# Kernel optimization log

Hardware: AMD Instinct MI355X
Metric: run time of the kernel (lower is better)

The kernel has to match this reference:

```python
"""Hybrid bidirectional encoder layer (parallel gated branches, Griffin/Hawk-style merge).

Inputs:  x (BATCH, SEQ, D_MODEL) float32, mem (BATCH, N_MEM, D_MODEL) float32, per-layer weights.
Output:  (BATCH, SEQ, D_MODEL).

Per layer:
  h = RMSNorm(x)
  one combined projection h @ w_in -> [NA q,k,v | retention q,k,v,gate | memory-xattn q | 3 branch gates]
  branch A: 2-D neighbourhood attention on the (ROWS x GRID_W) token grid, QK-norm, learned 2-D rel-pos bias
  branch B: bidirectional multi-scale retention (chunkwise recurrent, one scan per direction), group norm, swish gate
  branch C: cross-attention (4 heads, QK-norm) into RMSNorm(mem)
  each branch -> D_MODEL by its own matrix, merged by per-channel sigmoid gates, one output projection, residual add
  then RMSNorm -> squared-ReLU MLP -> residual add
"""
import jax, jax.numpy as jnp
from jax import lax
import numpy as np

D_MODEL = 2048
BATCH = 2
SEQ = 4096
DEPTH = 1

GRID_W = 64
N_MEM = 256

NA_HEADS = 8
NA_HEAD_DIM = 128
NA_MAX_ROWS = 8
NA_COLS = 16

RET_HEADS = 8
RET_QK_DIM = 128
RET_V_DIM = 256
RET_CHUNK = 128
ROPE_BASE = 10000.0

XA_HEADS = 4
XA_HEAD_DIM = 256

D_FF = 4 * D_MODEL
EPS = 1e-6

NA_W = NA_HEADS * NA_HEAD_DIM
RET_QK_W = RET_HEADS * RET_QK_DIM
RET_V_W = RET_HEADS * RET_V_DIM
XA_W = XA_HEADS * XA_HEAD_DIM
IN_SPLITS = (NA_W, NA_W, NA_W, RET_QK_W, RET_QK_W, RET_V_W, RET_V_W, XA_W, D_MODEL, D_MODEL, D_MODEL)
D_IN = sum(IN_SPLITS)


def rmsnorm(x, g):
    xf = x.astype(jnp.float32)
    y = xf * lax.rsqrt(jnp.mean(jnp.square(xf), axis=-1, keepdims=True) + EPS)
    return (y * g.astype(jnp.float32)).astype(x.dtype)


def split_heads(t, n_heads):
    b, s, w = t.shape
    return t.reshape(b, s, n_heads, w // n_heads).transpose(0, 2, 1, 3)


def merge_heads(t):
    b, h, s, d = t.shape
    return t.transpose(0, 2, 1, 3).reshape(b, s, h * d)


def rope(t):
    s, d = t.shape[2], t.shape[3]
    half = d // 2
    inv = jnp.power(jnp.float32(ROPE_BASE), -jnp.arange(half, dtype=jnp.float32) / half)
    ang = jnp.arange(s, dtype=jnp.float32)[:, None] * inv[None, :]
    cos = jnp.cos(ang).astype(t.dtype)
    sin = jnp.sin(ang).astype(t.dtype)
    t1, t2 = t[..., :half], t[..., half:]
    return jnp.concatenate([t1 * cos - t2 * sin, t1 * sin + t2 * cos], axis=-1)


def neighbourhood_attention(q, k, v, rpb):
    b, h, s, dh = q.shape
    rows = s // GRID_W
    kr = min(NA_MAX_ROWS, rows)
    kc = NA_COLS
    r = jnp.arange(rows)
    row_start = jnp.clip(r - kr // 2, 0, rows - kr)
    row_idx = row_start[:, None] + jnp.arange(kr)[None, :]
    c = jnp.arange(GRID_W)
    col_start = jnp.clip(c - kc // 2, 0, GRID_W - kc)
    col_ok = (c[None, :] >= col_start[:, None]) & (c[None, :] < col_start[:, None] + kc)
    qg = q.reshape(b, h, rows, GRID_W, dh)
    kg = k.reshape(b, h, rows, GRID_W, dh)[:, :, row_idx]
    vg = v.reshape(b, h, rows, GRID_W, dh)[:, :, row_idx]
    sc = jnp.einsum('bhrqd,bhrkwd->bhrqkw', qg, kg).astype(jnp.float32)
    dr = row_idx - r[:, None] + (NA_MAX_ROWS - 1)
    dc = jnp.clip(c[None, :] - c[:, None], -(kc - 1), kc - 1) + (kc - 1)
    bias = rpb[:, dr[:, None, :, None], dc[None, :, None, :]].astype(jnp.float32)
    sc = sc + bias[None]
    sc = jnp.where(col_ok[:, None, :], sc, -jnp.inf)
    p = jax.nn.softmax(sc.reshape(b, h, rows, GRID_W, kr * GRID_W), axis=-1)
    p = p.reshape(sc.shape).astype(v.dtype)
    o = jnp.einsum('bhrqkw,bhrkwd->bhrqd', p, vg)
    return o.reshape(b, h, s, dh)


def retention_one_direction(q, k, v, log_g, strict):
    b, h, s, dk = q.shape
    dv = v.shape[-1]
    c = RET_CHUNK
    n = s // c
    dt = q.dtype
    qc = q.reshape(b, h, n, c, dk)
    kc = k.reshape(b, h, n, c, dk)
    vc = v.reshape(b, h, n, c, dv)
    i = jnp.arange(c, dtype=jnp.float32)
    diff = i[:, None] - i[None, :]
    mask = (diff > 0) if strict else (diff >= 0)
    d_intra = jnp.where(mask[None], jnp.exp(log_g[:, None, None] * jnp.maximum(diff, 0.0)[None]), 0.0).astype(dt)
    sc = jnp.einsum('bhnid,bhnjd->bhnij', qc, kc) * d_intra[:, None]
    o_intra = jnp.einsum('bhnij,bhnje->bhnie', sc, vc)
    k_decay = jnp.exp(log_g[:, None] * (c - 1 - i)[None]).astype(dt)
    q_decay = jnp.exp(log_g[:, None] * (i + 1)[None]).astype(dt)
    kv = jnp.einsum('bhncd,bhnce->nbhde', kc * k_decay[:, None, :, None], vc)
    chunk_decay = jnp.exp(log_g * c).astype(dt)[:, None, None]

    def step(state, kv_n):
        return chunk_decay * state + kv_n, state

    _, states = lax.scan(step, jnp.zeros((b, h, dk, dv), kv.dtype), kv)
    o_inter = jnp.einsum('bhncd,nbhde->bhnce', qc * q_decay[:, None, :, None], states)
    return (o_intra + o_inter).reshape(b, h, s, dv)


def head_group_norm(o, g):
    of = o.astype(jnp.float32)
    mu = jnp.mean(of, axis=-1, keepdims=True)
    var = jnp.mean(jnp.square(of - mu), axis=-1, keepdims=True)
    y = (of - mu) * lax.rsqrt(var + EPS)
    return (merge_heads(y) * g.astype(jnp.float32)).astype(o.dtype)


def setup_inputs(seed: int = 0) -> dict:
    key = jax.random.key(seed)
    ks = jax.random.split(key, 24)
    f32 = jnp.float32

    def nrm(k, shape, scale):
        return jax.random.normal(k, shape, f32) * scale

    def gain(k, shape):
        return 1.0 + 0.02 * jax.random.normal(k, shape, f32)

    e = 5.0 + np.arange(RET_HEADS, dtype=np.float32)
    base_logit = jnp.asarray(np.log(np.power(2.0, e) - 1.0).astype(np.float32))
    return {
        'x': nrm(ks[0], (BATCH, SEQ, D_MODEL), 1.0),
        'mem': nrm(ks[1], (BATCH, N_MEM, D_MODEL), 1.0),
        'norm_mix_g': gain(ks[2], (DEPTH, D_MODEL)),
        'w_in': nrm(ks[3], (DEPTH, D_MODEL, D_IN), D_MODEL ** -0.5),
        'na_q_norm_g': gain(ks[4], (DEPTH, NA_HEAD_DIM)),
        'na_k_norm_g': gain(ks[5], (DEPTH, NA_HEAD_DIM)),
        'na_rpb': nrm(ks[6], (DEPTH, NA_HEADS, 2 * NA_MAX_ROWS - 1, 2 * NA_COLS - 1), 0.02),
        'ret_decay_logit_fwd': base_logit[None] + nrm(ks[7], (DEPTH, RET_HEADS), 0.01),
        'ret_decay_logit_bwd': base_logit[None] + nrm(ks[8], (DEPTH, RET_HEADS), 0.01),
        'ret_gn_g': gain(ks[9], (DEPTH, RET_V_W)),
        'mem_norm_g': gain(ks[10], (DEPTH, D_MODEL)),
        'w_mem_kv': nrm(ks[11], (DEPTH, D_MODEL, 2 * XA_W), D_MODEL ** -0.5),
        'xa_q_norm_g': gain(ks[12], (DEPTH, XA_HEAD_DIM)),
        'xa_k_norm_g': gain(ks[13], (DEPTH, XA_HEAD_DIM)),
        'w_br_na': nrm(ks[14], (DEPTH, NA_W, D_MODEL), NA_W ** -0.5),
        'w_br_ret': nrm(ks[15], (DEPTH, RET_V_W, D_MODEL), RET_V_W ** -0.5),
        'w_br_mem': nrm(ks[16], (DEPTH, XA_W, D_MODEL), XA_W ** -0.5),
        'w_out': nrm(ks[17], (DEPTH, D_MODEL, D_MODEL), D_MODEL ** -0.5),
        'norm_ffn_g': gain(ks[18], (DEPTH, D_MODEL)),
        'w_ff1': nrm(ks[19], (DEPTH, D_MODEL, D_FF), D_MODEL ** -0.5),
        'w_ff2': nrm(ks[20], (DEPTH, D_FF, D_MODEL), D_FF ** -0.5),
    }


def reference(x, mem, norm_mix_g, w_in, na_q_norm_g, na_k_norm_g, na_rpb,
              ret_decay_logit_fwd, ret_decay_logit_bwd, ret_gn_g, mem_norm_g, w_mem_kv,
              xa_q_norm_g, xa_k_norm_g, w_br_na, w_br_ret, w_br_mem, w_out,
              norm_ffn_g, w_ff1, w_ff2):
    split_at = [int(v) for v in np.cumsum(IN_SPLITS)[:-1]]
    for l in range(DEPTH):
        h = rmsnorm(x, norm_mix_g[l])
        proj = h @ w_in[l]
        (na_q, na_k, na_v, rq, rk, rv, rg, xq, g_na, g_ret, g_mem) = jnp.split(proj, split_at, axis=-1)

        qa = rmsnorm(split_heads(na_q, NA_HEADS), na_q_norm_g[l]) * (NA_HEAD_DIM ** -0.5)
        ka = rmsnorm(split_heads(na_k, NA_HEADS), na_k_norm_g[l])
        va = split_heads(na_v, NA_HEADS)
        o_na = merge_heads(neighbourhood_attention(qa, ka, va, na_rpb[l]))

        qr = rope(split_heads(rq, RET_HEADS))
        kr = rope(split_heads(rk, RET_HEADS)) * (RET_QK_DIM ** -0.5)
        vr = split_heads(rv, RET_HEADS)
        lg_f = jax.nn.log_sigmoid(ret_decay_logit_fwd[l].astype(jnp.float32))
        lg_b = jax.nn.log_sigmoid(ret_decay_logit_bwd[l].astype(jnp.float32))
        o_f = retention_one_direction(qr, kr, vr, lg_f, False)
        o_b = jnp.flip(retention_one_direction(jnp.flip(qr, 2), jnp.flip(kr, 2), jnp.flip(vr, 2), lg_b, True), 2)
        o_ret = head_group_norm(o_f + o_b, ret_gn_g[l]) * jax.nn.silu(rg)

        mkv = rmsnorm(mem, mem_norm_g[l]) @ w_mem_kv[l]
        mk, mv = jnp.split(mkv, 2, axis=-1)
        qx = rmsnorm(split_heads(xq, XA_HEADS), xa_q_norm_g[l]) * (XA_HEAD_DIM ** -0.5)
        kx = rmsnorm(split_heads(mk, XA_HEADS), xa_k_norm_g[l])
        vx = split_heads(mv, XA_HEADS)
        px = jax.nn.softmax(jnp.einsum('bhsd,bhmd->bhsm', qx, kx).astype(jnp.float32), axis=-1).astype(vx.dtype)
        o_mem = merge_heads(jnp.einsum('bhsm,bhmd->bhsd', px, vx))

        merged = (jax.nn.sigmoid(g_na) * (o_na @ w_br_na[l])
                  + jax.nn.sigmoid(g_ret) * (o_ret @ w_br_ret[l])
                  + jax.nn.sigmoid(g_mem) * (o_mem @ w_br_mem[l]))
        x = x + merged @ w_out[l]

        h2 = rmsnorm(x, norm_ffn_g[l])
        x = x + jnp.square(jax.nn.relu(h2 @ w_ff1[l])) @ w_ff2[l]
    return x
```

## Files before the change

### kernel.hip

```cpp
#include <hip/hip_runtime.h>
#include <cstdio>
#include <cstdint>

namespace pg8 {
#define PG8_LAS __attribute__((address_space(3)))
typedef unsigned short bf16_t;
typedef short bf16x8 __attribute__((ext_vector_type(8)));
typedef float f32x4 __attribute__((ext_vector_type(4)));
typedef float f32x2 __attribute__((ext_vector_type(2)));
typedef unsigned u32x4 __attribute__((ext_vector_type(4)));
typedef unsigned u32x2 __attribute__((ext_vector_type(2)));
constexpr int BM = 256, BK = 64, HALF = 128, HTB = HALF * BK * 2, STAGE_BYTES = 8 * HTB, NXCD = 8, WGM = 8;

__host__ __device__ __forceinline__ int lds_byte(int r, int c) { const int st = (r >> 4) * 2 + (c >> 5), rr = r & 15, cc = c & 31, ob = rr * 64 + cc * 2; return st * 1024 + (ob ^ (((ob >> 9) & 1) << 5)); }
__host__ __device__ __forceinline__ void stage_rc(int b, int& R, int& C) { const int st = b / 1024, sb = b % 1024, swz = sb ^ (((sb >> 9) & 1) << 5); R = (st >> 1) * 16 + swz / 64; C = (st & 1) * 32 + (swz % 64) / 2; }
__host__ __device__ __forceinline__ int perm32(int rho) { const int n = rho >> 4, i = rho & 15; return 8 * (i >> 2) + 4 * n + (i & 3); }

struct Unit { int pm, pn; };
struct Gemm { int lda, ldb, K; };

struct GridOrder {
    int nM, nN, nwg, G, c;
    __device__ void init(int M, int N, int G_, int c_) { nM = M / BM; nN = N / BM; nwg = nM * nN; G = G_; c = c_; }
    __device__ bool next(int i, Unit& u) const {
        const long L = (long)i * G + c; if (L >= nwg) return false;
        int wgid = (int)L; { const int q = nwg / NXCD, r = nwg % NXCD, xcd = wgid % NXCD, off = wgid / NXCD; wgid = (xcd < r ? xcd * (q + 1) : r * (q + 1) + (xcd - r) * q) + off; }
        const int nig = WGM * nN, gid = wgid / nig, fm = gid * WGM, gsz = (nM - fm) < WGM ? (nM - fm) : WGM;
        u.pm = fm + ((wgid % nig) % gsz); u.pn = (wgid % nig) / gsz; return true;
    }
};

__device__ __forceinline__ unsigned cvt_pk_bf16(float lo, float hi) { unsigned r; asm volatile("v_cvt_pk_bf16_f32 %0, %1, %2" : "=v"(r) : "v"(lo), "v"(hi)); return r; }
__device__ __forceinline__ void store8(bf16_t* p, f32x4 v0, f32x4 v1) { u32x4 w; w.x = cvt_pk_bf16(v0[0], v0[1]); w.y = cvt_pk_bf16(v0[2], v0[3]); w.z = cvt_pk_bf16(v1[0], v1[1]); w.w = cvt_pk_bf16(v1[2], v1[3]); *(u32x4*)p = w; }
__device__ __forceinline__ void store4(bf16_t* p, f32x4 v0) { u32x2 w; w.x = cvt_pk_bf16(v0[0], v0[1]); w.y = cvt_pk_bf16(v0[2], v0[3]); *(u32x2*)p = w; }
__device__ __forceinline__ float bf2f(unsigned short h) { return __uint_as_float((unsigned)h << 16); }
__device__ __forceinline__ void load8(const bf16_t* p, f32x4& v0, f32x4& v1) { const u32x4 w = *(const u32x4*)p;
    v0[0] = __uint_as_float(w.x << 16); v0[1] = __uint_as_float(w.x & 0xffff0000u); v0[2] = __uint_as_float(w.y << 16); v0[3] = __uint_as_float(w.y & 0xffff0000u);
    v1[0] = __uint_as_float(w.z << 16); v1[1] = __uint_as_float(w.z & 0xffff0000u); v1[2] = __uint_as_float(w.w << 16); v1[3] = __uint_as_float(w.w & 0xffff0000u); }
__device__ __forceinline__ float fexp2(float x) { return __builtin_amdgcn_exp2f(x); }
__device__ __forceinline__ float frcp(float x) { return __builtin_amdgcn_rcpf(x); }
__device__ __forceinline__ float sigmoidf_(float x) { return frcp(1.f + fexp2(-1.4426950408889634f * x)); }

template <class Epi, class Sched, bool ALIGN_EPI>
__device__ __forceinline__ void gemm_phase(PG8_LAS unsigned char* lds, const Gemm g, const Sched& S, const Epi& E) {
    int tid_ = threadIdx.x; asm volatile("" : "+v"(tid_));
    const int tid = tid_, wid = __builtin_amdgcn_readfirstlane(tid >> 6), lane = tid & 63, wr = wid >> 2, wc = wid & 3, fr = lane & 15, fq = lane >> 4;
    const int K = g.K, nt = K / BK;
    unsigned voffA[2], voffB[2];
#pragma unroll
    for (int i = 0; i < 2; ++i) { int R, C; stage_rc(tid * 16 + i * 8192, R, C); const int Rb = Epi::PERM ? ((R & ~31) + perm32(R & 31)) : R;
        voffA[i] = (unsigned)(R * g.lda + C) * 2u; voffB[i] = (unsigned)(Rb * g.ldb + C) * 2u; }
    const size_t kstep = (size_t)(BK * 2);
    const size_t hstepA = (size_t)HALF * g.lda * 2, hstepB = (size_t)HALF * g.ldb * 2;
    const unsigned ldsw = (unsigned)wid * 1024u;
    const int aoff = lds_byte(wr * 64 + fr, fq * 8), boff = lds_byte(wc * 32 + fr, fq * 8);
#define PG8_SA(b, h) (((b) * 2 + (h)) * HTB)
#define PG8_SB(b, h) ((4 + (b) * 2 + (h)) * HTB)
#define PG8_STAGE(bufoff, gbase, voff) do { _Pragma("unroll") for (int _i = 0; _i < 2; ++_i) \
        __builtin_amdgcn_global_load_lds((const unsigned*)((const char*)(gbase) + (voff)[_i]), (PG8_LAS unsigned*)(lds + (bufoff) + ldsw + _i * 8192), 16, 0, 0); } while (0)
#define PG8_LDA(dst, b, h) do { _Pragma("unroll") for (int m = 0; m < 4; ++m) _Pragma("unroll") for (int k = 0; k < 2; ++k) dst[m][k] = *(const PG8_LAS bf16x8*)(lds + PG8_SA(b, h) + aoff + m * 2048 + k * 1024); } while (0)
#define PG8_LDB(dst, b, h) do { _Pragma("unroll") for (int n = 0; n < 2; ++n) _Pragma("unroll") for (int k = 0; k < 2; ++k) dst[n][k] = *(const PG8_LAS bf16x8*)(lds + PG8_SB(b, h) + boff + n * 2048 + k * 1024); } while (0)
#define PG8_MMA(ai, bj, At, Bt) do { __builtin_amdgcn_s_setprio(1); _Pragma("unroll") for (int m = 0; m < 4; ++m) _Pragma("unroll") for (int n = 0; n < 2; ++n) _Pragma("unroll") for (int k = 0; k < 2; ++k) \
        acc[ai][bj][m][n] = __builtin_amdgcn_mfma_f32_16x16x32_bf16(Bt[n][k], At[m][k], acc[ai][bj][m][n], 0, 0, 0); __builtin_amdgcn_s_setprio(0); } while (0)
#define PG8_WAIT_V(n) asm volatile("s_waitcnt vmcnt(" #n ")" ::: "memory")
#define PG8_WAIT_L(n) asm volatile("s_waitcnt lgkmcnt(" #n ")" ::: "memory")
#define PG8_BAR __builtin_amdgcn_s_barrier()
#define PG8_SCHED __builtin_amdgcn_sched_barrier(0)
    Unit cur, nxt; int ui = 0;
    if (!S.next(0, cur)) return;
    f32x4 acc[2][2][4][2];
#pragma unroll
    for (int a = 0; a < 2; ++a)
#pragma unroll
        for (int b = 0; b < 2; ++b)
#pragma unroll
            for (int m = 0; m < 4; ++m)
#pragma unroll
                for (int n = 0; n < 2; ++n) acc[a][b][m][n] = (f32x4){0.f, 0.f, 0.f, 0.f};
    bf16x8 At[4][2], B0[2][2], B1[2][2];
    const char* cA; const char* cB; S.ptrs(cur, cA, cB);
    PG8_STAGE(PG8_SB(0, 0), cB, voffB); PG8_STAGE(PG8_SB(0, 1), cB + hstepB, voffB); PG8_STAGE(PG8_SA(0, 0), cA, voffA); PG8_STAGE(PG8_SA(0, 1), cA + hstepA, voffA);
    if (wr == 1) PG8_BAR;
    PG8_WAIT_V(2); PG8_BAR;
    PG8_STAGE(PG8_SB(1, 0), cB + kstep, voffB); PG8_STAGE(PG8_SA(1, 0), cA + kstep, voffA); PG8_STAGE(PG8_SB(1, 1), cB + hstepB + kstep, voffB);
    PG8_WAIT_V(6); PG8_BAR;
    for (;;) {
        const bool has_next = S.next(ui + 1, nxt);
        const char* nA = cA; const char* nB = cB; if (has_next) S.ptrs(nxt, nA, nB);
        for (int t = 0; t < nt; t += 2) {
            const bool last = (t == nt - 2);
            const char* a1 = cA + (size_t)(t + 1) * kstep;
            const char* a2 = last ? nA : cA + (size_t)(t + 2) * kstep; const char* b2 = last ? nB : cB + (size_t)(t + 2) * kstep;
            const char* a3 = a2 + kstep; const char* b3 = b2 + kstep;
            PG8_LDB(B0, 0, 0); PG8_LDB(B1, 0, 1); PG8_SCHED; PG8_LDA(At, 0, 0); PG8_STAGE(PG8_SA(1, 1), a1 + hstepA, voffA);
            PG8_WAIT_V(8); PG8_WAIT_L(0); PG8_BAR; PG8_MMA(0, 0, At, B0); PG8_MMA(0, 1, At, B1); PG8_BAR; PG8_SCHED;
            PG8_LDA(At, 0, 1); PG8_STAGE(PG8_SB(0, 0), b2, voffB); PG8_STAGE(PG8_SB(0, 1), b2 + hstepB, voffB); PG8_STAGE(PG8_SA(0, 0), a2, voffA);
            PG8_WAIT_V(8); PG8_WAIT_L(0); PG8_BAR; PG8_MMA(1, 0, At, B0); PG8_MMA(1, 1, At, B1); PG8_BAR; PG8_SCHED;
            PG8_LDB(B0, 1, 0); PG8_LDB(B1, 1, 1); PG8_SCHED; PG8_LDA(At, 1, 0); PG8_STAGE(PG8_SA(0, 1), a2 + hstepA, voffA);
            PG8_WAIT_V(8); PG8_WAIT_L(0); PG8_BAR; PG8_MMA(0, 0, At, B0); PG8_MMA(0, 1, At, B1); PG8_BAR; PG8_SCHED;
            PG8_LDA(At, 1, 1); PG8_STAGE(PG8_SB(1, 0), b3, voffB); PG8_STAGE(PG8_SB(1, 1), b3 + hstepB, voffB); PG8_STAGE(PG8_SA(1, 0), a3, voffA);
            PG8_WAIT_V(8); PG8_WAIT_L(0); PG8_BAR; PG8_MMA(1, 0, At, B0); PG8_MMA(1, 1, At, B1); PG8_BAR; PG8_SCHED;
        }
        if constexpr (ALIGN_EPI) { if (wr == 0) PG8_BAR; }
        if constexpr (!Epi::AFTER_DRAIN) { int fr2 = fr, fq2 = fq; asm volatile("" : "+v"(fr2), "+v"(fq2)); E(acc, cur, wr, wc, fr2, fq2); }
        if (!has_next) break;
#pragma unroll
        for (int a = 0; a < 2; ++a)
#pragma unroll
            for (int b = 0; b < 2; ++b)
#pragma unroll
                for (int m = 0; m < 4; ++m)
#pragma unroll
                    for (int n = 0; n < 2; ++n) acc[a][b][m][n] = (f32x4){0.f, 0.f, 0.f, 0.f};
        cur = nxt; cA = nA; cB = nB; ++ui;
        if constexpr (ALIGN_EPI) { if (wr == 1) PG8_BAR; }
    }
    PG8_WAIT_V(0);
    if constexpr (!ALIGN_EPI) { if (wr == 0) PG8_BAR; }
    PG8_BAR;
    if constexpr (Epi::AFTER_DRAIN) { int fr2 = fr, fq2 = fq; asm volatile("" : "+v"(fr2), "+v"(fq2)); E.fused(acc, cur, wr, wc, fr2, fq2, lds, wid, lane); }
#undef PG8_SA
#undef PG8_SB
#undef PG8_STAGE
#undef PG8_LDA
#undef PG8_LDB
#undef PG8_MMA
#undef PG8_WAIT_V
#undef PG8_WAIT_L
#undef PG8_BAR
#undef PG8_SCHED
}
}

namespace mk {
using pg8::bf16_t; using pg8::f32x4; using pg8::f32x2; using pg8::u32x4; using pg8::u32x2; using pg8::Unit;
constexpr int D = 2048, BATCH = 2, SEQ = 4096, M = BATCH * SEQ, D_IN = 16384, D_FF = 8192, N_MEM = 256;
constexpr float EPS = 1e-6f, LOG2E = 1.4426950408889634f;
constexpr size_t MiB = 1u << 20;
constexpr size_t WS_CTL = 0, CTL_ZERO_BYTES = 1 * MiB;
constexpr size_t WS_COS = 1 * MiB, WS_SIN = 2 * MiB;
constexpr size_t WS_SSQ_NAQ = 3 * MiB, WS_SSQ_NAK = 4 * MiB;
constexpr size_t WS_SSQ_XQ = 5 * MiB, WS_XL = 5 * MiB + 512 * 1024;
constexpr size_t WS_SSQ_X1 = 6 * MiB;
constexpr size_t WS_TAB = 6 * MiB + 512 * 1024;
constexpr int TAB_CS_NAQ = 0, TAB_CS_MK = 128, TAB_L2F = 384, TAB_L2B = 392, TAB_SSQ_MK = 1024;
constexpr size_t WS_MEMN = 8 * MiB, WS_MK = 10 * MiB, WS_MVT = 11 * MiB;
constexpr size_t WS_WIN = 16 * MiB, WS_WFF1 = 80 * MiB, WS_WFF2 = 112 * MiB, WS_WRET = 144 * MiB, WS_WOUT = 152 * MiB, WS_WNA = 160 * MiB, WS_WMEM = 164 * MiB, WS_WMKV = 168 * MiB;
constexpr size_t WS_NAQKV = 176 * MiB, WS_K0 = 224 * MiB, WS_RG = 240 * MiB, WS_XQ = 272 * MiB, WS_GATES = 288 * MiB;
constexpr size_t WS_AR = 384 * MiB, WS_BR = 448 * MiB, WS_END = 512 * MiB;
constexpr size_t WS_KV = WS_WIN;
constexpr size_t WS_ORET = 16 * MiB, WS_OMEM = 48 * MiB;
constexpr size_t WS_MERGED = WS_NAQKV;
constexpr size_t WS_X1B = WS_AR;
constexpr size_t WS_HFF = 176 * MiB;
constexpr size_t DO_HN = 0, DO_KT = 0, DO_XP = 32 * MiB, DO_ONA = 48 * MiB;

struct SchedGrid {
    pg8::GridOrder o; const char* A; const char* B; size_t ta, tb;
    __device__ __forceinline__ bool next(int i, Unit& u) const { return o.next(i, u); }
    __device__ __forceinline__ void ptrs(const Unit& u, const char*& a, const char*& b) const { a = A + (size_t)u.pm * ta; b = B + (size_t)u.pn * tb; }
};
struct SchedProj {
    pg8::GridOrder o; const char* hn_; const char* wt_;
    __device__ __forceinline__ bool next(int i, Unit& u) const { return o.next(i, u); }
    __device__ __forceinline__ void ptrs(const Unit& u, const char*& a, const char*& b) const {
        const char* h = hn_ + (size_t)u.pm * (256u * 2048u * 2u); const char* w = wt_ + (size_t)u.pn * (256u * 2048u * 2u);
        const bool sw = (u.pn >= 20 && u.pn < 28); a = sw ? w : h; b = sw ? h : w; }
};
struct SchedOne { bool has; Unit u; const char* a; const char* b;
    __device__ __forceinline__ bool next(int i, Unit& uu) const { if (i != 0 || !has) return false; uu = u; return true; }
    __device__ __forceinline__ void ptrs(const Unit&, const char*& aa, const char*& bb) const { aa = a; bb = b; }
};

#define MK_ROWS_BEGIN _Pragma("unroll") for (int ai = 0; ai < 2; ++ai) { _Pragma("unroll") for (int m = 0; m < 4; ++m) { const int rl = ai * 128 + wr * 64 + m * 16 + fr;
#define MK_ROWS_END __builtin_amdgcn_sched_barrier(0); } }
__device__ __forceinline__ float sq8(const f32x4& a, const f32x4& b) { return (a[0] * a[0] + a[1] * a[1]) + (a[2] * a[2] + a[3] * a[3]) + (b[0] * b[0] + b[1] * b[1]) + (b[2] * b[2] + b[3] * b[3]); }
__device__ __forceinline__ float red_fq(float s) { s += __shfl_xor(s, 16); s += __shfl_xor(s, 32); return s; }

struct EpiProj {
    static constexpr bool PERM = true, AFTER_DRAIN = false;
    unsigned char* ws;
    __device__ __forceinline__ void operator()(const f32x4 (&acc)[2][2][4][2], const Unit& u, int wr, int wc, int fr, int fq) const {
        bf16_t* const naqkv = (bf16_t*)(ws + WS_NAQKV); bf16_t* const k0 = (bf16_t*)(ws + WS_K0); bf16_t* const rg = (bf16_t*)(ws + WS_RG); bf16_t* const xq = (bf16_t*)(ws + WS_XQ);
        bf16_t* const gates = (bf16_t*)(ws + WS_GATES); bf16_t* const ar = (bf16_t*)(ws + WS_AR); bf16_t* const br = (bf16_t*)(ws + WS_BR);
        float* const ssq_naq = (float*)(ws + WS_SSQ_NAQ); float* const ssq_nak = (float*)(ws + WS_SSQ_NAK); float* const ssq_xq = (float*)(ws + WS_SSQ_XQ);
        const float* const cosT = (const float*)(ws + WS_COS); const float* const sinT = (const float*)(ws + WS_SIN); const float* const tab = (const float*)(ws + WS_TAB);
        const int pn = u.pn, row0 = u.pm * 256, cw = wc * 32 + 8 * fq;
        if (pn < 8) {
            const bool isq = pn < 4; float* ssq = isq ? ssq_naq : ssq_nak; const int hb = isq ? 2 * pn : 2 * (pn - 4);
            f32x4 c0 = (f32x4){1.f, 1.f, 1.f, 1.f}, c1 = c0; if (isq) { c0 = *(const f32x4*)(tab + TAB_CS_NAQ + cw); c1 = *(const f32x4*)(tab + TAB_CS_NAQ + cw + 4); }
            MK_ROWS_BEGIN  const int row = row0 + rl;
#pragma unroll
                for (int bj = 0; bj < 2; ++bj) { const f32x4 v0 = acc[ai][bj][m][0], v1 = acc[ai][bj][m][1]; const float q = red_fq(sq8(v0, v1));
                    if (fq == 0) ssq[(size_t)row * 32 + (hb + bj) * 4 + wc] = q;
                    pg8::store8(naqkv + (size_t)row * 3072 + pn * 256 + bj * 128 + cw, v0 * c0, v1 * c1); }  MK_ROWS_END
        } else if (pn < 12) {
            MK_ROWS_BEGIN  const int row = row0 + rl;
#pragma unroll
                for (int bj = 0; bj < 2; ++bj) pg8::store8(naqkv + (size_t)row * 3072 + pn * 256 + bj * 128 + cw, acc[ai][bj][m][0], acc[ai][bj][m][1]);  MK_ROWS_END
        } else if (pn < 20) {
            const bool isq = pn < 16; const int head = 2 * (pn & 3) + (wc >> 1), i0 = 32 * (wc & 1) + 8 * fq;
            const float l2f = tab[TAB_L2F + head], l2b = tab[TAB_L2B + head];
            MK_ROWS_BEGIN  const int row = row0 + rl, s = row & 4095, b = row >> 12;
                const f32x4 cs0 = *(const f32x4*)(cosT + s * 64 + i0), cs1 = *(const f32x4*)(cosT + s * 64 + i0 + 4), sn0 = *(const f32x4*)(sinT + s * 64 + i0), sn1 = *(const f32x4*)(sinT + s * 64 + i0 + 4);
                const f32x4 a0 = acc[ai][0][m][0], a1 = acc[ai][0][m][1], b0 = acc[ai][1][m][0], b1 = acc[ai][1][m][1];
                const f32x4 lo0 = a0 * cs0 - b0 * sn0, lo1 = a1 * cs1 - b1 * sn1, hi0 = a0 * sn0 + b0 * cs0, hi1 = a1 * sn1 + b1 * cs1;
                if (isq) { const int c = row & 255; const float df = pg8::fexp2(l2f * (float)(c + 1)), db = pg8::fexp2(l2b * (float)(256 - c));
                    bf16_t* d = ar + ((size_t)(b * 8 + head) * 4096 + s) * 512 + 256 + i0;
                    pg8::store8(d, lo0 * df, lo1 * df); pg8::store8(d + 64, hi0 * df, hi1 * df); pg8::store8(d + 128, lo0 * db, lo1 * db); pg8::store8(d + 192, hi0 * db, hi1 * db);
                } else { const float sc = 0.08838834764831845f; bf16_t* d = k0 + (size_t)row * 1024 + head * 128 + i0;
                    pg8::store8(d, lo0 * sc, lo1 * sc); pg8::store8(d + 64, hi0 * sc, hi1 * sc); }  MK_ROWS_END
        } else if (pn < 28) {
            const int hv = pn - 20, b = u.pm >> 4, nc = u.pm & 15;
            bf16_t* base = br + ((size_t)((b * 8 + hv) * 16 + nc) * 256) * 512;
            MK_ROWS_BEGIN
#pragma unroll
                for (int bj = 0; bj < 2; ++bj) pg8::store8(base + (size_t)rl * 512 + bj * 128 + cw, acc[ai][bj][m][0], acc[ai][bj][m][1]);  MK_ROWS_END
        } else if (pn < 36) {
            MK_ROWS_BEGIN  const int row = row0 + rl;
#pragma unroll
                for (int bj = 0; bj < 2; ++bj) { f32x4 v0 = acc[ai][bj][m][0], v1 = acc[ai][bj][m][1];
#pragma unroll
                    for (int e = 0; e < 4; ++e) { v0[e] = v0[e] * pg8::sigmoidf_(v0[e]); v1[e] = v1[e] * pg8::sigmoidf_(v1[e]); }
                    pg8::store8(rg + (size_t)row * 2048 + (pn - 28) * 256 + bj * 128 + cw, v0, v1); }  MK_ROWS_END
        } else if (pn < 40) {
            MK_ROWS_BEGIN  const int row = row0 + rl;
                const float q = red_fq(sq8(acc[ai][0][m][0], acc[ai][0][m][1]) + sq8(acc[ai][1][m][0], acc[ai][1][m][1]));
                if (fq == 0) ssq_xq[(size_t)row * 16 + (pn - 36) * 4 + wc] = q;
#pragma unroll
                for (int bj = 0; bj < 2; ++bj) pg8::store8(xq + (size_t)row * 1024 + (pn - 36) * 256 + bj * 128 + cw, acc[ai][bj][m][0], acc[ai][bj][m][1]);  MK_ROWS_END
        } else {
            MK_ROWS_BEGIN  const int row = row0 + rl;
#pragma unroll
                for (int bj = 0; bj < 2; ++bj) { f32x4 v0 = acc[ai][bj][m][0], v1 = acc[ai][bj][m][1];
#pragma unroll
                    for (int e = 0; e < 4; ++e) { v0[e] = pg8::sigmoidf_(v0[e]); v1[e] = pg8::sigmoidf_(v1[e]); }
                    pg8::store8(gates + (size_t)row * 6144 + (pn - 40) * 256 + bj * 128 + cw, v0, v1); }  MK_ROWS_END
        }
    }
};
struct EpiMKV {
    static constexpr bool PERM = true, AFTER_DRAIN = false;
    bf16_t *mk, *mvt; float* tabw; const float* tab; int mode;
    __device__ __forceinline__ void operator()(const f32x4 (&acc)[2][2][4][2], const Unit& u, int wr, int wc, int fr, int fq) const {
        const int cw = wc * 32 + 8 * fq, row0 = u.pm * 256;
        if (mode == 0) {
            MK_ROWS_BEGIN  const int row = row0 + rl;
                const float q = red_fq(sq8(acc[ai][0][m][0], acc[ai][0][m][1]) + sq8(acc[ai][1][m][0], acc[ai][1][m][1]));
                if (fq == 0) tabw[TAB_SSQ_MK + row * 16 + u.pn * 4 + wc] = q;
#pragma unroll
                for (int bj = 0; bj < 2; ++bj) { const f32x4 c0 = *(const f32x4*)(tab + TAB_CS_MK + bj * 128 + cw), c1 = *(const f32x4*)(tab + TAB_CS_MK + bj * 128 + cw + 4);
                    pg8::store8(mk + (size_t)row * 1024 + u.pn * 256 + bj * 128 + cw, acc[ai][bj][m][0] * c0, acc[ai][bj][m][1] * c1); }  MK_ROWS_END
        } else {
            MK_ROWS_BEGIN  const int row = row0 + rl;
#pragma unroll
                for (int bj = 0; bj < 2; ++bj) pg8::store8(mvt + (size_t)row * 512 + u.pn * 256 + bj * 128 + cw, acc[ai][bj][m][0], acc[ai][bj][m][1]);  MK_ROWS_END
        }
    }
};
struct EpiF32 {
    static constexpr bool PERM = false, AFTER_DRAIN = false;
    float* C;
    __device__ __forceinline__ void operator()(const f32x4 (&acc)[2][2][4][2], const Unit&, int wr, int wc, int fr, int fq) const {
        const int col0 = wc * 32 + 4 * fq;
        MK_ROWS_BEGIN  float* rowp = C + (size_t)rl * 256 + col0;
#pragma unroll
            for (int bj = 0; bj < 2; ++bj)
#pragma unroll
                for (int n = 0; n < 2; ++n) *(f32x4*)(rowp + bj * 128 + n * 16) = acc[ai][bj][m][n];  MK_ROWS_END
    }
};
struct EpiP {
    static constexpr bool PERM = true, AFTER_DRAIN = false;
    bf16_t* P; float l2f, l2b;
    __device__ __forceinline__ void operator()(const f32x4 (&acc)[2][2][4][2], const Unit&, int wr, int wc, int fr, int fq) const {
        const int cw = wc * 32 + 8 * fq;
        MK_ROWS_BEGIN  const int c = rl; const float rowf = -l2f * (float)(c + 1);
#pragma unroll
            for (int bj = 0; bj < 2; ++bj) { f32x4 v[2] = {acc[ai][bj][m][0], acc[ai][bj][m][1]};
#pragma unroll
                for (int n = 0; n < 2; ++n)
#pragma unroll
                    for (int e = 0; e < 4; ++e) { const int cp = bj * 128 + cw + 4 * n + e;
                        const float ex = (c >= cp) ? (-l2f * (float)(cp + 1)) : (l2b * (float)(cp - c) + rowf);
                        v[n][e] *= pg8::fexp2(ex); }
                pg8::store8(P + (size_t)c * 512 + bj * 128 + cw, v[0], v[1]); }  MK_ROWS_END
    }
};
struct EpiGN {
    static constexpr bool PERM = true, AFTER_DRAIN = true;
    bf16_t* oret; const bf16_t* rgv; const float* gn;
    __device__ __forceinline__ void fused(f32x4 (&acc)[2][2][4][2], const Unit&, int wr, int wc, int fr, int fq, PG8_LAS unsigned char* lds, int wid, int lane) const {
        PG8_LAS f32x2* P = (PG8_LAS f32x2*)lds;
        const int cw = wc * 32 + 8 * fq;
        MK_ROWS_BEGIN  float s = 0.f;
#pragma unroll
            for (int bj = 0; bj < 2; ++bj)
#pragma unroll
                for (int n = 0; n < 2; ++n) { const f32x4 x = acc[ai][bj][m][n]; s += (x[0] + x[1]) + (x[2] + x[3]); }
            s = red_fq(s); const float mw = s * (1.0f / 64.0f); float q = 0.f;
#pragma unroll
            for (int bj = 0; bj < 2; ++bj)
#pragma unroll
                for (int n = 0; n < 2; ++n) { const f32x4 d = acc[ai][bj][m][n] - mw; q += (d[0] * d[0] + d[1] * d[1]) + (d[2] * d[2] + d[3] * d[3]); }
            q = red_fq(q);
            if (fq == 0) P[rl * 4 + wc] = (f32x2){mw, q};  MK_ROWS_END
        asm volatile("s_waitcnt lgkmcnt(0)" ::: "memory"); __builtin_amdgcn_s_barrier(); asm volatile("" ::: "memory");
        f32x4 g0[2], g1[2];
#pragma unroll
        for (int bj = 0; bj < 2; ++bj) { g0[bj] = *(const f32x4*)(gn + bj * 128 + cw); g1[bj] = *(const f32x4*)(gn + bj * 128 + cw + 4); }
        MK_ROWS_BEGIN  const f32x2 a = P[rl * 4 + 0], b = P[rl * 4 + 1], c = P[rl * 4 + 2], d = P[rl * 4 + 3];
            const float mt = (a.x + b.x + c.x + d.x) * 0.25f;
            const float da = a.x - mt, db = b.x - mt, dc = c.x - mt, dd = d.x - mt;
            const float m2 = (a.y + b.y) + (c.y + d.y) + 64.0f * ((da * da + db * db) + (dc * dc + dd * dd));
            const float rstd = 1.0f / sqrtf(m2 * (1.0f / 256.0f) + EPS);
#pragma unroll
            for (int bj = 0; bj < 2; ++bj) { f32x4 r0, r1; pg8::load8(rgv + (size_t)rl * 2048 + bj * 128 + cw, r0, r1);
                const f32x4 o0 = (acc[ai][bj][m][0] - mt) * rstd * g0[bj] * r0, o1 = (acc[ai][bj][m][1] - mt) * rstd * g1[bj] * r1;
                pg8::store8(oret + (size_t)rl * 2048 + bj * 128 + cw, o0, o1); }  MK_ROWS_END
        asm volatile("s_waitcnt lgkmcnt(0)" ::: "memory"); __builtin_amdgcn_s_barrier(); asm volatile("" ::: "memory");
    }
};
struct EpiXS {
    static constexpr bool PERM = true, AFTER_DRAIN = false;
    bf16_t* xp; float* xl; const float* ssq_q; const float* ssq_k;
    __device__ __forceinline__ void operator()(const f32x4 (&acc)[2][2][4][2], const Unit&, int wr, int wc, int fr, int fq) const {
        const int cw = wc * 32 + 8 * fq;
        float rk[2][8];
#pragma unroll
        for (int bj = 0; bj < 2; ++bj)
#pragma unroll
            for (int j = 0; j < 8; ++j) { const f32x4 p = *(const f32x4*)(ssq_k + (size_t)(bj * 128 + cw + j) * 16); rk[bj][j] = rsqrtf(((p[0] + p[1]) + (p[2] + p[3])) * (1.0f / 256.0f) + EPS) * LOG2E; }
        MK_ROWS_BEGIN  const f32x4 pq = *(const f32x4*)(ssq_q + (size_t)rl * 16); const float rq = rsqrtf(((pq[0] + pq[1]) + (pq[2] + pq[3])) * (1.0f / 256.0f) + EPS);
            float s = 0.f;
#pragma unroll
            for (int bj = 0; bj < 2; ++bj) { f32x4 v[2] = {acc[ai][bj][m][0], acc[ai][bj][m][1]};
#pragma unroll
                for (int n = 0; n < 2; ++n)
#pragma unroll
                    for (int e = 0; e < 4; ++e) { v[n][e] = pg8::fexp2(v[n][e] * rq * rk[bj][4 * n + e]); s += v[n][e]; }
                pg8::store8(xp + (size_t)rl * 1024 + bj * 128 + cw, v[0], v[1]); }
            s = red_fq(s); if (fq == 0) xl[(size_t)rl * 16 + wc] = s;  MK_ROWS_END
    }
};
struct EpiXO {
    static constexpr bool PERM = true, AFTER_DRAIN = false;
    bf16_t* omem; const float* xl;
    __device__ __forceinline__ void operator()(const f32x4 (&acc)[2][2][4][2], const Unit&, int wr, int wc, int fr, int fq) const {
        const int cw = wc * 32 + 8 * fq;
        MK_ROWS_BEGIN  const f32x4 p = *(const f32x4*)(xl + (size_t)rl * 16); const float il = pg8::frcp((p[0] + p[1]) + (p[2] + p[3]));
#pragma unroll
            for (int bj = 0; bj < 2; ++bj) pg8::store8(omem + (size_t)rl * 1024 + bj * 128 + cw, acc[ai][bj][m][0] * il, acc[ai][bj][m][1] * il);  MK_ROWS_END
    }
};
template <bool FIRST> struct EpiGate {
    static constexpr bool PERM = true, AFTER_DRAIN = false;
    bf16_t* merged; const bf16_t* gate;
    __device__ __forceinline__ void operator()(const f32x4 (&acc)[2][2][4][2], const Unit& u, int wr, int wc, int fr, int fq) const {
        const int cw = wc * 32 + 8 * fq;
        MK_ROWS_BEGIN  const size_t row = (size_t)u.pm * 256 + rl;
#pragma unroll
            for (int bj = 0; bj < 2; ++bj) { const int col = u.pn * 256 + bj * 128 + cw; f32x4 g0, g1; pg8::load8(gate + row * 6144 + col, g0, g1);
                f32x4 v0 = acc[ai][bj][m][0] * g0, v1 = acc[ai][bj][m][1] * g1;
                if (!FIRST) { f32x4 t0, t1; pg8::load8(merged + row * 2048 + col, t0, t1); v0 += t0; v1 += t1; }
                pg8::store8(merged + row * 2048 + col, v0, v1); }  MK_ROWS_END
    }
};
struct EpiWout {
    static constexpr bool PERM = false, AFTER_DRAIN = true;
    const float* x; float* x1; bf16_t* x1b; float* ssq;
    __device__ __forceinline__ void fused(f32x4 (&acc)[2][2][4][2], const Unit& u, int wr, int wc, int fr, int fq, PG8_LAS unsigned char* lds, int wid, int lane) const {
        PG8_LAS float* P = (PG8_LAS float*)lds;
        const int col0 = u.pn * 256 + wc * 32 + 4 * fq;
        MK_ROWS_BEGIN  const size_t off = ((size_t)u.pm * 256 + rl) * 2048 + col0; float q = 0.f;
#pragma unroll
            for (int bj = 0; bj < 2; ++bj)
#pragma unroll
                for (int n = 0; n < 2; ++n) { const f32x4 v = *(const f32x4*)(x + off + bj * 128 + n * 16) + acc[ai][bj][m][n];
                    *(f32x4*)(x1 + off + bj * 128 + n * 16) = v; pg8::store4(x1b + off + bj * 128 + n * 16, v); q += (v[0] * v[0] + v[1] * v[1]) + (v[2] * v[2] + v[3] * v[3]); }
            q = red_fq(q); if (fq == 0) P[rl * 4 + wc] = q;  MK_ROWS_END
        asm volatile("s_waitcnt lgkmcnt(0)" ::: "memory"); __builtin_amdgcn_s_barrier(); asm volatile("" ::: "memory");
        if (threadIdx.x < 256) { const int r = threadIdx.x; const f32x4 p = *(const PG8_LAS f32x4*)(P + r * 4); ssq[((size_t)u.pm * 256 + r) * 8 + u.pn] = (p[0] + p[1]) + (p[2] + p[3]); }
        asm volatile("s_waitcnt lgkmcnt(0)" ::: "memory"); __builtin_amdgcn_s_barrier(); asm volatile("" ::: "memory");
    }
};
struct EpiFF1 {
    static constexpr bool PERM = true, AFTER_DRAIN = false;
    bf16_t* hff; const float* ssq;
    __device__ __forceinline__ void operator()(const f32x4 (&acc)[2][2][4][2], const Unit& u, int wr, int wc, int fr, int fq) const {
        const int cw = wc * 32 + 8 * fq;
        MK_ROWS_BEGIN  const size_t row = (size_t)u.pm * 256 + rl; const f32x4 p0 = *(const f32x4*)(ssq + row * 8), p1 = *(const f32x4*)(ssq + row * 8 + 4);
            const float r = rsqrtf((((p0[0] + p0[1]) + (p0[2] + p0[3])) + ((p1[0] + p1[1]) + (p1[2] + p1[3]))) * (1.0f / 2048.0f) + EPS);
#pragma unroll
            for (int bj = 0; bj < 2; ++bj) { f32x4 v0 = acc[ai][bj][m][0] * r, v1 = acc[ai][bj][m][1] * r;
#pragma unroll
                for (int e = 0; e < 4; ++e) { const float a = fmaxf(v0[e], 0.f), b = fmaxf(v1[e], 0.f); v0[e] = a * a; v1[e] = b * b; }
                pg8::store8(hff + row * 8192 + u.pn * 256 + bj * 128 + cw, v0, v1); }  MK_ROWS_END
    }
};
struct EpiFF2 {
    static constexpr bool PERM = false, AFTER_DRAIN = false;
    float* out;
    __device__ __forceinline__ void operator()(const f32x4 (&acc)[2][2][4][2], const Unit& u, int wr, int wc, int fr, int fq) const {
        const int col0 = u.pn * 256 + wc * 32 + 4 * fq;
        MK_ROWS_BEGIN  const size_t off = ((size_t)u.pm * 256 + rl) * 2048 + col0;
#pragma unroll
            for (int bj = 0; bj < 2; ++bj)
#pragma unroll
                for (int n = 0; n < 2; ++n) { float* p = out + off + bj * 128 + n * 16; *(f32x4*)p = *(const f32x4*)p + acc[ai][bj][m][n]; }  MK_ROWS_END
    }
};
#undef MK_ROWS_BEGIN
#undef MK_ROWS_END
}

namespace na {
using bf16 = unsigned short;
using bf16x8 = __attribute__((ext_vector_type(8))) short;
using s16x4  = __attribute__((ext_vector_type(4))) short;
using f32x16 = __attribute__((ext_vector_type(16))) float;
using f32x4  = __attribute__((ext_vector_type(4))) float;
using u32x4  = __attribute__((ext_vector_type(4))) unsigned;
constexpr int DH = 128, NW = 8, QBLK = 32, KVBLK = 64, LDQ = 3072;
constexpr size_t SHM_V = KVBLK * DH * 2, SHM_K = KVBLK * DH * 2;
constexpr int OFF_RK = 2 * SHM_V + 2 * SHM_K;
constexpr int OFF_BIAS = OFF_RK + 768 * 4;
constexpr int BIAS_PAD = 64, BIAS_N = 64 + 15 * 31 + 79;
constexpr int OFF_LI = OFF_BIAS + ((BIAS_N * 4 + 15) / 16) * 16;
constexpr int NA_LDS_BYTES = OFF_LI + NW * 64 * 4;
#define KSWZ(row, colB) ((row) * 256 + ((colB) ^ (((row) & 7) << 4)))
#define SBAR() __builtin_amdgcn_sched_barrier(0)
__device__ __forceinline__ int crow(int r, int hi) { return (r & 3) + 8 * (r >> 2) + 4 * hi; }
__device__ __forceinline__ unsigned cvtpk(float lo, float hi) { unsigned r; asm volatile("v_cvt_pk_bf16_f32 %0, %1, %2" : "=v"(r) : "v"(lo), "v"(hi)); return r; }

__device__ __forceinline__ void procP(f32x16& p0, f32x16& p1, float& lsum, bool inwin, const float* rk_t  , const float* bias_l  ,
                                      float rqs, int cs, int hi) {
  if (!inwin) { p0 = f32x16{}; p1 = f32x16{}; return; }
#pragma unroll
  for (int g = 0; g < 4; ++g) {
    const f32x4 k0 = *(const f32x4*)(rk_t + 8 * g + 4 * hi), k1 = *(const f32x4*)(rk_t + 32 + 8 * g + 4 * hi);
#pragma unroll
    for (int e = 0; e < 4; ++e) { const int r = 4 * g + e; const int w0 = e + 8 * g + 4 * hi, w1 = w0 + 32;
      const float x0 = fmaf(p0[r], rqs * k0[e], bias_l[w0]), x1 = fmaf(p1[r], rqs * k1[e], bias_l[w1]);
      const float e0 = __builtin_amdgcn_exp2f(x0), e1 = __builtin_amdgcn_exp2f(x1);
      const float v0 = ((unsigned)(w0 - cs) < 16u) ? e0 : 0.f, v1 = ((unsigned)(w1 - cs) < 16u) ? e1 : 0.f;
      p0[r] = v0; p1[r] = v1; lsum += v0 + v1; }
  }
}
__device__ __forceinline__ void packP(const f32x16& p0, const f32x16& p1, bf16x8& pa0, bf16x8& pa1, bf16x8& pa2, bf16x8& pa3) {
#define PK4(P, BASE, OUT) do { unsigned a0 = cvtpk(P[BASE + 0], P[BASE + 1]), a1 = cvtpk(P[BASE + 2], P[BASE + 3]);   \
    unsigned b0 = cvtpk(P[BASE + 4], P[BASE + 5]), b1 = cvtpk(P[BASE + 6], P[BASE + 7]);                              \
    auto r0 = __builtin_amdgcn_permlane32_swap(a0, b0, false, false); auto r1 = __builtin_amdgcn_permlane32_swap(a1, b1, false, false); \
    u32x4 w = {r0[0], r1[0], r0[1], r1[1]}; OUT = *reinterpret_cast<bf16x8*>(&w); } while (0)
  PK4(p0, 0, pa0); PK4(p0, 8, pa1); PK4(p1, 0, pa2); PK4(p1, 8, pa3);
#undef PK4
}
__device__ __forceinline__ void qkt(f32x16& p0, f32x16& p1, const bf16* Ks, const bf16x8* qr, int r32, int hi) {
  p0 = f32x16{}; p1 = f32x16{};
#pragma unroll
  for (int d0 = 0; d0 < 8; ++d0) { int cb = (d0 * 16 + hi * 8) * 2;
    bf16x8 b0 = *reinterpret_cast<const bf16x8*>((const char*)Ks + KSWZ(r32, cb));
    bf16x8 b1 = *reinterpret_cast<const bf16x8*>((const char*)Ks + KSWZ(32 + r32, cb));
    p0 = __builtin_amdgcn_mfma_f32_32x32x16_bf16(b0, qr[d0], p0, 0, 0, 0);
    p1 = __builtin_amdgcn_mfma_f32_32x32x16_bf16(b1, qr[d0], p1, 0, 0, 0); }
}
__device__ __forceinline__ int v_st(int k, int c) { const int kk = (k & ~0xC) | ((k & 4) << 1) | ((k & 8) >> 1); return ((kk >> 3) * 4 + (c >> 5)) * 512 + ((kk & 7) * 32 + (c & 31)) * 2; }
__device__ __forceinline__ int v_rd_base(int lane) { return ((lane & 3) << 3) | (((lane >> 2) & 3) << 6) | (((lane >> 4) & 1) << 5) | (((lane >> 5) & 1) << 8); }
constexpr int v_rd_off(int d0, int ks, int half) { return d0 * 512 + ks * 4096 + half * 2048; }
template <int OFF> __device__ __forceinline__ s16x4 tr_read(int vb) {
  s16x4 r; asm volatile("ds_read_b64_tr_b16 %0, %1 offset:%2" : "=&v"(r) : "v"(vb), "i"(OFF) : "memory"); return r;
}
template <int D0> __device__ __forceinline__ void pv_one(f32x16& od, int vb, bf16x8 pa0, bf16x8 pa1, bf16x8 pa2, bf16x8 pa3) {
  const s16x4 l0 = tr_read<v_rd_off(D0, 0, 0)>(vb), h0 = tr_read<v_rd_off(D0, 0, 1)>(vb), l1 = tr_read<v_rd_off(D0, 1, 0)>(vb), h1 = tr_read<v_rd_off(D0, 1, 1)>(vb);
  const s16x4 l2 = tr_read<v_rd_off(D0, 2, 0)>(vb), h2 = tr_read<v_rd_off(D0, 2, 1)>(vb), l3 = tr_read<v_rd_off(D0, 3, 0)>(vb), h3 = tr_read<v_rd_off(D0, 3, 1)>(vb);
  asm volatile("s_waitcnt lgkmcnt(0)" ::: "memory"); SBAR();
#define PK(L, H) (bf16x8){L[0], L[1], L[2], L[3], H[0], H[1], H[2], H[3]}
  od = __builtin_amdgcn_mfma_f32_32x32x16_bf16(pa0, PK(l0, h0), od, 0, 0, 0);
  od = __builtin_amdgcn_mfma_f32_32x32x16_bf16(pa1, PK(l1, h1), od, 0, 0, 0);
  od = __builtin_amdgcn_mfma_f32_32x32x16_bf16(pa2, PK(l2, h2), od, 0, 0, 0);
  od = __builtin_amdgcn_mfma_f32_32x32x16_bf16(pa3, PK(l3, h3), od, 0, 0, 0);
#undef PK
}
__device__ __forceinline__ void pv_d0(f32x16* o, int vb, bf16x8 pa0, bf16x8 pa1, bf16x8 pa2, bf16x8 pa3) {
  pv_one<0>(o[0], vb, pa0, pa1, pa2, pa3); pv_one<1>(o[1], vb, pa0, pa1, pa2, pa3); pv_one<2>(o[2], vb, pa0, pa1, pa2, pa3); pv_one<3>(o[3], vb, pa0, pa1, pa2, pa3);
}

__device__ __forceinline__ void na_unit(int b, int h, int i4, const bf16* __restrict__ qkv, const float* __restrict__ ssq_q, const float* __restrict__ ssq_k,
                                        const float* __restrict__ rpb, bf16* __restrict__ ona, char* lds) {
  int tid_ = threadIdx.x; asm volatile("" : "+v"(tid_));
  const int tid = tid_, wid = __builtin_amdgcn_readfirstlane(tid >> 6), lane = tid & 63, r32 = lane & 31, hi = lane >> 5;
  bf16* V_lds = (bf16*)lds; bf16* K_lds = (bf16*)(lds + 2 * SHM_V);
  float* rkL = (float*)(lds + OFF_RK); float* biasL = (float*)(lds + OFF_BIAS); float* li_l = (float*)(lds + OFF_LI) + wid * 64;
  const int NT = (i4 == 0 || i4 == 15) ? 8 : 12, rbase = (i4 == 0) ? 0 : ((i4 == 15) ? 56 : 4 * i4 - 4);
  const int qrow = 4 * i4 + (wid >> 1), qc = 32 * (wid & 1) + r32;
  int rs = qrow - 4; rs = rs < 0 ? 0 : (rs > 56 ? 56 : rs);
  int cs = qc - 8; cs = cs < 0 ? 0 : (cs > 48 ? 48 : cs);
  const size_t tok_q = (size_t)b * 4096 + qrow * 64 + qc, tok_k0 = (size_t)b * 4096 + rbase * 64;
  for (int i = tid; i < NT * 64; i += 512) { const f32x4 p = *(const f32x4*)(ssq_k + (tok_k0 + i) * 32 + h * 4); rkL[i] = rsqrtf(((p[0] + p[1]) + (p[2] + p[3])) * (1.0f / 128.0f) + 1e-6f); }
  for (int i = tid; i < BIAS_N; i += 512) { const int j = i - BIAS_PAD; biasL[i] = (j >= 0 && j < 15 * 31) ? rpb[h * 465 + j] * 1.4426950408889634f : 0.f; }
  float rqs; { const f32x4 p = *(const f32x4*)(ssq_q + tok_q * 32 + h * 4); rqs = rsqrtf(((p[0] + p[1]) + (p[2] + p[3])) * (1.0f / 128.0f) + 1e-6f) * 1.4426950408889634f; }
  float l_reg = 0; f32x16 o[4] = {}; bf16x8 qr[8];
  const bf16* Qw = qkv + tok_q * LDQ + h * 128 + hi * 8;
#pragma unroll
  for (int d0 = 0; d0 < 8; ++d0) qr[d0] = *reinterpret_cast<const bf16x8*>(Qw + d0 * 16);
  const bf16* Kh = qkv + tok_k0 * LDQ + 1024 + h * 128; const bf16* Vh = qkv + tok_k0 * LDQ + 2048 + h * 128;
  const int sr = tid >> 4, sc = (tid & 15) * 8, vst0 = v_st(sr, sc), vst1 = v_st(32 + sr, sc);
  const int vb0 = (int)(uintptr_t)V_lds + v_rd_base(lane);
  struct { bf16x8 vs0, vs1, ks0, ks1; } sr_[1];
#define SLOAD(i, k0) do { sr_[i].vs0 = *(const bf16x8*)(&Vh[(long)((k0) + sr) * LDQ + sc]); sr_[i].vs1 = *(const bf16x8*)(&Vh[(long)((k0) + 32 + sr) * LDQ + sc]); \
    sr_[i].ks0 = *(const bf16x8*)(&Kh[(long)((k0) + sr) * LDQ + sc]); sr_[i].ks1 = *(const bf16x8*)(&Kh[(long)((k0) + 32 + sr) * LDQ + sc]); } while (0)
#define SWRITE(bb, i) do { *(bf16x8*)((char*)V_lds + (bb) * SHM_V + vst0) = sr_[i].vs0;          \
    *(bf16x8*)((char*)V_lds + (bb) * SHM_V + vst1) = sr_[i].vs1; int kc = sc * 2;               \
    *(bf16x8*)((char*)K_lds + (bb) * SHM_K + KSWZ(sr, kc)) = sr_[i].ks0;                       \
    *(bf16x8*)((char*)K_lds + (bb) * SHM_K + KSWZ(32 + sr, kc)) = sr_[i].ks1; } while (0)
#define SWAIT() asm volatile("s_waitcnt vmcnt(0)" ::: "memory")
#define TILE_ARGS(j) ((unsigned)(rbase + (j) - rs) < 8u), rkL + (j) * 64, biasL + BIAS_PAD + (rbase + (j) - qrow + 7) * 31 + 15 - qc, rqs, cs, hi
  f32x16 p0, p1; bf16x8 pa0, pa1, pa2, pa3;
  SLOAD(0, 0); asm volatile("s_waitcnt vmcnt(0)" ::: "memory"); SWRITE(0, 0); SLOAD(0, KVBLK); __syncthreads();
  for (int j = 0; j < NT; ++j) {
    const int bo = j & 1;
    SBAR(); qkt(p0, p1, (const bf16*)((const char*)K_lds + bo * SHM_K), qr, r32, hi);
    procP(p0, p1, l_reg, TILE_ARGS(j));
    packP(p0, p1, pa0, pa1, pa2, pa3); SBAR();
    pv_d0(o, vb0 + bo * (int)SHM_V, pa0, pa1, pa2, pa3);
    if (j + 1 < NT) {
      __syncthreads();
      SWAIT(); SWRITE(bo ^ 1, 0);
      if (j + 2 < NT) SLOAD(0, (j + 2) * KVBLK);
      __syncthreads();
    }
  }
  { auto rr = __builtin_amdgcn_permlane32_swap(__float_as_uint(l_reg), __float_as_uint(l_reg), false, false); l_reg = __uint_as_float(rr[0]) + __uint_as_float(rr[1]); }
  if (hi == 0) li_l[r32] = l_reg; asm volatile("s_waitcnt lgkmcnt(0)" ::: "memory");
  float rli[16];
#pragma unroll
  for (int r = 0; r < 16; ++r) rli[r] = __builtin_amdgcn_rcpf(li_l[crow(r, hi)]);
  bf16* Ow = ona + ((size_t)b * 4096 + qrow * 64 + 32 * (wid & 1)) * 1024 + h * 128;
#pragma unroll
  for (int r = 0; r < 16; ++r) { const int orow = crow(r, hi);
#pragma unroll
    for (int d0 = 0; d0 < 4; ++d0) { const float v = o[d0][r] * rli[r]; unsigned u = __float_as_uint(v); u += 0x7fffu + ((u >> 16) & 1u); Ow[(size_t)orow * 1024 + d0 * 32 + r32] = (bf16)(u >> 16); } }
  __syncthreads();
#undef SLOAD
#undef SWRITE
#undef SWAIT
#undef TILE_ARGS
}
#undef KSWZ
#undef SBAR
}

constexpr int NWAVES = 8;
constexpr int RING_OFF = 0, RING_BYTES = 131072;
constexpr int LDSCTL_OFF = RING_BYTES, MISC_OFF = LDSCTL_OFF + 320;
constexpr int LDS_BYTES = 147456;
static_assert(MISC_OFF + 128 <= LDS_BYTES && na::NA_LDS_BYTES <= RING_BYTES, "LDS map");
constexpr int CW_TMO = 0, CW_BAR = 4096;

#define GAS __attribute__((address_space(1)))
#define LAS __attribute__((address_space(3)))
typedef unsigned short bf16;
typedef unsigned v4u __attribute__((ext_vector_type(4)));
typedef float f32x4 __attribute__((ext_vector_type(4)));
typedef GAS unsigned gu32;
#define LDS_WAIT() asm volatile("s_waitcnt lgkmcnt(0)" ::: "memory")
#define VM_WAIT() asm volatile("s_waitcnt vmcnt(0)" ::: "memory")
__device__ __forceinline__ unsigned f2bf(float f) { unsigned u = __builtin_bit_cast(unsigned, f); return (u + 0x7fffu + ((u >> 16) & 1u)) >> 16; }
__device__ __forceinline__ unsigned pk2(float lo, float hi) { return f2bf(lo) | (f2bf(hi) << 16); }
__device__ __forceinline__ float bf2f_(unsigned h) { return __uint_as_float(h << 16); }

#define XB_TMO      128
#define XB_XCNT(j)  (256  + 64 * (j))
#define XB_XSUB(j)  (1280 + 64 * (j))
#define XB_XGEN(j)  (2304 + 64 * (j))
#define XB_TOP      3328
#define XB_TOPGEN   3392
#define XCD_BAR_WORDS 3456
#define XB_SPIN_CAP (1u << 18)
__device__ __forceinline__ unsigned xb_ld(unsigned* p)              { return __hip_atomic_load(p, __ATOMIC_RELAXED, __HIP_MEMORY_SCOPE_AGENT); }
__device__ __forceinline__ unsigned xb_add(unsigned* p, unsigned v) { return __hip_atomic_fetch_add(p, v, __ATOMIC_RELAXED, __HIP_MEMORY_SCOPE_AGENT); }
__device__ __forceinline__ unsigned xb_xcc_id() { return (unsigned)__builtin_amdgcn_s_getreg((3 << 11) | 20) & 0xFu; }
#define XB_SPIN(cond, bar) do { unsigned _sp = 0; while (cond) { __builtin_amdgcn_s_sleep(1); \
    if ((++_sp & 255u) == 0u) { if (xb_ld(&(bar)[XB_TMO])) break; if (_sp > XB_SPIN_CAP) { atomicAdd(&(bar)[XB_TMO], 1u); break; } } } } while (0)
struct XcdBarrier { unsigned* bar; unsigned x; volatile LAS unsigned* st; };
__device__ __forceinline__ XcdBarrier xcd_barrier_post(unsigned* bar, volatile LAS unsigned* st) {
    XcdBarrier b; b.bar = bar; b.x = xb_xcc_id(); b.st = st;
    if (threadIdx.x == 0) (void)xb_add(&bar[XB_XCNT(b.x)], 1u);
    return b;
}
__device__ __forceinline__ void xcd_barrier_complete(unsigned* bar, unsigned x, unsigned& nloc, unsigned& nx) {
    const unsigned G = gridDim.x * gridDim.y * gridDim.z;
    unsigned sum, cnt, mine, sp = 0u;
    for (;;) {
        sum = 0u; cnt = 0u; mine = 0u;
#pragma unroll
        for (unsigned j = 0; j < 16; ++j) { const unsigned c = xb_ld(&bar[XB_XCNT(j)]); sum += c; cnt += (c > 0u) ? 1u : 0u; mine = (j == x) ? c : mine; }
        if (sum == G) break;
        __builtin_amdgcn_s_sleep(1);
        if ((++sp & 255u) == 0u) { if (xb_ld(&bar[XB_TMO])) break; if (sp > XB_SPIN_CAP) { atomicAdd(&bar[XB_TMO], 1u); break; } }
    }
    nloc = mine > 0u ? mine : 1u; nx = cnt > 0u ? cnt : 1u;
}
__device__ __forceinline__ void xcd_barrier(const XcdBarrier& b) {
    asm volatile("s_waitcnt vmcnt(0)" ::: "memory");
    __syncthreads();
    if (threadIdx.x == 0) {
        unsigned* bar = b.bar;
        __builtin_amdgcn_s_waitcnt(0);
        unsigned nloc = b.st[0], nx = b.st[1];
        if (nloc == 0u) { xcd_barrier_complete(bar, b.x, nloc, nx); b.st[0] = nloc; b.st[1] = nx; }
        const unsigned old = xb_add(&bar[XB_XSUB(b.x)], 1u);
        const unsigned gen = old / nloc;
        if (old + 1u == (gen + 1u) * nloc) {
            __builtin_amdgcn_fence(__ATOMIC_RELEASE, "agent");
            asm volatile("s_waitcnt vmcnt(0)" ::: "memory");
            const unsigned og = xb_add(&bar[XB_TOP], 1u);
            const unsigned tg = og / nx;
            if (og + 1u == (tg + 1u) * nx) xb_add(&bar[XB_TOPGEN], 1u);
            else XB_SPIN(xb_ld(&bar[XB_TOPGEN]) == tg, bar);
            __builtin_amdgcn_fence(__ATOMIC_ACQUIRE, "agent");
            xb_add(&bar[XB_XGEN(b.x)], 1u);
            asm volatile("s_waitcnt vmcnt(0)" ::: "memory");
        } else {
            XB_SPIN(xb_ld(&bar[XB_XGEN(b.x)]) == gen, bar);
            __builtin_amdgcn_fence(__ATOMIC_ACQUIRE, "agent");
            asm volatile("s_waitcnt vmcnt(0)" ::: "memory");
        }
    }
    __syncthreads();
}

__device__ __forceinline__ float wave_sum(float v) {
#pragma unroll
    for (int o = 1; o < 64; o <<= 1) v += __shfl_xor(v, o);
    return v;
}
__device__ __forceinline__ void p0_item(const float* __restrict__ W, int ldw, int k0, int n0, bf16* __restrict__ WT, int ldt, int dA, int dB, const float* __restrict__ kscale, LAS float* scr, int lane) {
    const int c16 = lane & 15, kr = lane >> 4;
#pragma unroll
    for (int it = 0; it < 16; ++it) { const int k = 4 * it + kr;
        f32x4 v = *(const f32x4*)(W + (size_t)(k0 + k) * ldw + n0 + 4 * c16);
        if (kscale) v = v * kscale[k0 + k];
        *(LAS f32x4*)(scr + k * 64 + ((4 * c16) ^ (8 * ((k >> 3) & 7)))) = v; }
    LDS_WAIT(); asm volatile("" ::: "memory");
    const int c = lane & 7;
#pragma unroll
    for (int j = 0; j < 8; ++j) { const int n = (lane >> 3) + 8 * j; const LAS float* s = scr + (8 * c) * 64 + (n ^ (8 * c));
        v4u o; o.x = pk2(s[0 * 64], s[1 * 64]); o.y = pk2(s[2 * 64], s[3 * 64]); o.z = pk2(s[4 * 64], s[5 * 64]); o.w = pk2(s[6 * 64], s[7 * 64]);
        const int drow = (n < 32) ? dA + n : dB + n - 32;
        *(GAS v4u*)(WT + (size_t)drow * ldt + k0 + 8 * c) = o; }
    LDS_WAIT(); asm volatile("" ::: "memory");
}
__device__ __forceinline__ void rms_row_to_bf16(const float* __restrict__ xrow, const float* __restrict__ g, bf16* __restrict__ orow, int lane) {
    const f32x4* xr = (const f32x4*)xrow + lane; const f32x4* gr = (const f32x4*)g + lane;
    f32x4 v[8]; float s = 0.f;
#pragma unroll
    for (int j = 0; j < 8; ++j) { v[j] = xr[64 * j]; s += (v[j].x * v[j].x + v[j].y * v[j].y) + (v[j].z * v[j].z + v[j].w * v[j].w); }
    const float r = rsqrtf(wave_sum(s) * (1.f / 2048.f) + mk::EPS);
    unsigned long long* o8 = (unsigned long long*)orow + lane;
#pragma unroll
    for (int j = 0; j < 8; ++j) { const f32x4 gg = gr[64 * j]; o8[64 * j] = (unsigned long long)pk2(v[j].x * r * gg.x, v[j].y * r * gg.y) | ((unsigned long long)pk2(v[j].z * r * gg.z, v[j].w * r * gg.w) << 32); }
}
__device__ __forceinline__ int win_dest_row(int n32  ) {
    const int pn = n32 >> 3, ga = n32 & 7;
    if (pn < 12 || pn >= 20) return n32 * 32;
    const int gs = 4 * ((ga >> 1) & 1) + 2 * (ga >> 2) + (ga & 1);
    return (pn * 8 + gs) * 32;
}

struct Args { const float* in[21]; float* out; unsigned char* ws; };

__global__ void __launch_bounds__(NWAVES * 64, 2) mk_fwd(Args args) {
    extern __shared__ __attribute__((aligned(16))) unsigned char lds[];
    LAS unsigned char* ldsl = (LAS unsigned char*)lds;
    volatile LAS unsigned* MISC = (volatile LAS unsigned*)(ldsl + MISC_OFF);
    const int tid = threadIdx.x, lane = tid & 63, wave = __builtin_amdgcn_readfirstlane(tid >> 6);
    const int G = gridDim.x, bx = blockIdx.x;
    const int vcu = (G % 8 == 0) ? (bx % 8) * (G / 8) + bx / 8 : bx;
    unsigned char* ws = args.ws; unsigned char* dob = (unsigned char*)args.out;
    gu32* ctl = (gu32*)(ws + mk::WS_CTL);
#define I_x args.in[0]
#define I_mem args.in[1]
#define I_g_mix args.in[2]
#define I_w_in args.in[3]
#define I_gq args.in[4]
#define I_gk args.in[5]
#define I_rpb args.in[6]
#define I_lgf_in args.in[7]
#define I_lgb_in args.in[8]
#define I_gn args.in[9]
#define I_g_mem args.in[10]
#define I_w_mkv args.in[11]
#define I_gxq args.in[12]
#define I_gxk args.in[13]
#define I_w_na args.in[14]
#define I_w_ret args.in[15]
#define I_w_memb args.in[16]
#define I_w_out args.in[17]
#define I_g_ffn args.in[18]
#define I_w_ff1 args.in[19]
#define I_w_ff2 args.in[20]
#define I_out args.out
#define cosT ((float*)(ws + mk::WS_COS))
#define sinT ((float*)(ws + mk::WS_SIN))
#define ssq_naq ((float*)(ws + mk::WS_SSQ_NAQ))
#define ssq_nak ((float*)(ws + mk::WS_SSQ_NAK))
#define ssq_xq ((float*)(ws + mk::WS_SSQ_XQ))
#define xl ((float*)(ws + mk::WS_XL))
#define ssq_x1 ((float*)(ws + mk::WS_SSQ_X1))
#define tab ((float*)(ws + mk::WS_TAB))
#define MEMN ((bf16*)(ws + mk::WS_MEMN))
#define MKb ((bf16*)(ws + mk::WS_MK))
#define MVT ((bf16*)(ws + mk::WS_MVT))
#define WinT ((bf16*)(ws + mk::WS_WIN))
#define Wff1T ((bf16*)(ws + mk::WS_WFF1))
#define Wff2T ((bf16*)(ws + mk::WS_WFF2))
#define WretT ((bf16*)(ws + mk::WS_WRET))
#define WoutT ((bf16*)(ws + mk::WS_WOUT))
#define WnaT ((bf16*)(ws + mk::WS_WNA))
#define WmemT ((bf16*)(ws + mk::WS_WMEM))
#define WmkvT ((bf16*)(ws + mk::WS_WMKV))
#define NAQKV ((bf16*)(ws + mk::WS_NAQKV))
#define K0 ((bf16*)(ws + mk::WS_K0))
#define RG ((bf16*)(ws + mk::WS_RG))
#define XQ ((bf16*)(ws + mk::WS_XQ))
#define GATES ((bf16*)(ws + mk::WS_GATES))
#define AR ((bf16*)(ws + mk::WS_AR))
#define BR ((bf16*)(ws + mk::WS_BR))
#define KV ((float*)(ws + mk::WS_KV))
#define ORET ((bf16*)(ws + mk::WS_ORET))
#define OMEM ((bf16*)(ws + mk::WS_OMEM))
#define MERGED ((bf16*)(ws + mk::WS_MERGED))
#define X1B ((bf16*)(ws + mk::WS_X1B))
#define HFF ((bf16*)(ws + mk::WS_HFF))
#define HN ((bf16*)(dob + mk::DO_HN))
#define KT ((bf16*)(dob + mk::DO_KT))
#define XP ((bf16*)(dob + mk::DO_XP))
#define ONA ((bf16*)(dob + mk::DO_ONA))
    for (int u = tid; u < (LDS_BYTES - LDSCTL_OFF) / 4; u += NWAVES * 64) ((LAS unsigned*)(ldsl + LDSCTL_OFF))[u] = 0u;
    __syncthreads();
    XcdBarrier bar = xcd_barrier_post((unsigned*)(ctl + CW_BAR), MISC + 8);
#define GRID_BAR() xcd_barrier(bar)
    LAS float* scr = (LAS float*)(ldsl + RING_OFF + wave * 16384);
    const int gw = vcu * NWAVES + wave, NGW = G * NWAVES;

    {
        for (int i = gw * 64 + lane; i < 4096 * 64; i += NGW * 64) { const int s = i >> 6, f = i & 63;
            const float inv = powf(10000.0f, -(float)f / 64.0f), ang = (float)s * inv; cosT[i] = cosf(ang); sinT[i] = sinf(ang); }
        if (bx == 0) {
            if (tid < 128) tab[mk::TAB_CS_NAQ + tid] = I_gq[tid] * I_gk[tid] * 0.08838834764831845f;
            if (tid < 256) tab[mk::TAB_CS_MK + tid] = I_gxq[tid] * I_gxk[tid] * 0.0625f;
            if (tid < 8) { tab[mk::TAB_L2F + tid] = -log1pf(expf(-I_lgf_in[tid])) * mk::LOG2E; tab[mk::TAB_L2B + tid] = -log1pf(expf(-I_lgb_in[tid])) * mk::LOG2E; }
        }
        for (int m = gw; m < 512; m += NGW) rms_row_to_bf16(I_mem + (size_t)m * 2048, I_g_mem, MEMN + (size_t)m * 2048, lane);
        for (int it = gw; it < 32 * 32; it += NGW) { const int kb = it >> 5, nb = it & 31; p0_item(I_w_mkv, 2048, 64 * kb, 64 * nb, WmkvT, 2048, 64 * nb, 64 * nb + 32, nullptr, scr, lane); }
    }
    GRID_BAR();
    if (vcu < 16) {
        mk::SchedOne S; S.has = true; const pg8::Gemm g{2048, 2048, 2048};
        mk::EpiMKV E{MKb, MVT, tab, tab, 0};
        if (vcu < 8) { S.u.pm = vcu >> 2; S.u.pn = vcu & 3; S.a = (const char*)(MEMN + (size_t)S.u.pm * 256 * 2048); S.b = (const char*)(WmkvT + (size_t)S.u.pn * 256 * 2048); E.mode = 0; }
        else { const int c = vcu - 8; S.u.pm = c >> 1; S.u.pn = c & 1; S.a = (const char*)(WmkvT + (size_t)(1024 + S.u.pm * 256) * 2048); S.b = (const char*)(MEMN + (size_t)S.u.pn * 256 * 2048); E.mode = 1; }
        pg8::gemm_phase<mk::EpiMKV, mk::SchedOne, false>(ldsl + RING_OFF, g, S, E);
    } else {
        const int gw2 = (vcu - 16) * NWAVES + wave, NGW2 = (G - 16) * NWAVES;
        constexpr int I_IN = 32 * 256, I_FF1 = 32 * 128, I_FF2 = 128 * 32, I_RET = 32 * 32, I_OUT = 32 * 32, I_NA = 16 * 32, I_MEM = 16 * 32;
        constexpr int NITEMS = I_IN + I_FF1 + I_FF2 + I_RET + I_OUT + I_NA + I_MEM;
        for (int it = gw2; it < NITEMS; it += NGW2) {
            int r = it;
            if (r < I_IN) { const int kb = r >> 8, nb = r & 255; p0_item(I_w_in, 16384, 64 * kb, 64 * nb, WinT, 2048, win_dest_row(2 * nb), win_dest_row(2 * nb + 1), nullptr, scr, lane); continue; } r -= I_IN;
            if (r < I_FF1) { const int kb = r >> 7, nb = r & 127; p0_item(I_w_ff1, 8192, 64 * kb, 64 * nb, Wff1T, 2048, 64 * nb, 64 * nb + 32, I_g_ffn, scr, lane); continue; } r -= I_FF1;
            if (r < I_FF2) { const int kb = r >> 5, nb = r & 31; p0_item(I_w_ff2, 2048, 64 * kb, 64 * nb, Wff2T, 8192, 64 * nb, 64 * nb + 32, nullptr, scr, lane); continue; } r -= I_FF2;
            if (r < I_RET) { const int kb = r >> 5, nb = r & 31; p0_item(I_w_ret, 2048, 64 * kb, 64 * nb, WretT, 2048, 64 * nb, 64 * nb + 32, nullptr, scr, lane); continue; } r -= I_RET;
            if (r < I_OUT) { const int kb = r >> 5, nb = r & 31; p0_item(I_w_out, 2048, 64 * kb, 64 * nb, WoutT, 2048, 64 * nb, 64 * nb + 32, nullptr, scr, lane); continue; } r -= I_OUT;
            if (r < I_NA) { const int kb = r >> 5, nb = r & 31; p0_item(I_w_na, 2048, 64 * kb, 64 * nb, WnaT, 1024, 64 * nb, 64 * nb + 32, nullptr, scr, lane); continue; } r -= I_NA;
            { const int kb = r >> 5, nb = r & 31; p0_item(I_w_memb, 2048, 64 * kb, 64 * nb, WmemT, 1024, 64 * nb, 64 * nb + 32, nullptr, scr, lane); }
        }
        for (int m = gw2; m < mk::M; m += NGW2) rms_row_to_bf16(I_x + (size_t)m * 2048, I_g_mix, HN + (size_t)m * 2048, lane);
    }
    GRID_BAR();
    {
        mk::SchedProj S; S.o.init(mk::M, mk::D_IN, G, bx); S.hn_ = (const char*)HN; S.wt_ = (const char*)WinT;
        const pg8::Gemm g{2048, 2048, 2048};
        mk::EpiProj E{ws};
        pg8::gemm_phase<mk::EpiProj, mk::SchedProj, true>(ldsl + RING_OFF, g, S, E);
    }
    GRID_BAR();
    {
        const int c = bx, bh = c >> 4, nc = c & 15, b = bh >> 3, h = bh & 7;
        const float l2f = tab[mk::TAB_L2F + h], l2b = tab[mk::TAB_L2B + h];
        {
            bf16* kt = KT + (size_t)c * 65536; const bf16* ksrc = K0 + ((size_t)b * 4096 + nc * 256) * 1024 + h * 128;
            LAS float* t = scr;
            const int tok0 = wave * 32;
#pragma unroll
            for (int it = 0; it < 8; ++it) { const int tr = 4 * it + (lane >> 4), c8 = (lane & 15) * 8; const v4u w = *(const v4u*)(ksrc + (size_t)(tok0 + tr) * 1024 + c8);
                LAS float* d = t + tr * 128 + (c8 ^ (8 * (tr >> 3))); d[0] = bf2f_(w.x & 0xffffu); d[1] = bf2f_(w.x >> 16); d[2] = bf2f_(w.y & 0xffffu); d[3] = bf2f_(w.y >> 16);
                d[4] = bf2f_(w.z & 0xffffu); d[5] = bf2f_(w.z >> 16); d[6] = bf2f_(w.w & 0xffffu); d[7] = bf2f_(w.w >> 16); }
            LDS_WAIT(); asm volatile("" ::: "memory");
            const int q = lane & 3;
            float df[8], db[8];
#pragma unroll
            for (int i = 0; i < 8; ++i) { const int tk = tok0 + 8 * q + i; df[i] = pg8::fexp2(l2f * (float)(255 - tk)); db[i] = pg8::fexp2(l2b * (float)tk); }
#pragma unroll
            for (int j = 0; j < 8; ++j) { const int dk = (lane >> 2) + 16 * j; const LAS float* s = t + (8 * q) * 128 + (dk ^ (8 * q));
                float v[8];
#pragma unroll
                for (int i = 0; i < 8; ++i) v[i] = s[i * 128];
                v4u o; o.x = pk2(v[0] * df[0], v[1] * df[1]); o.y = pk2(v[2] * df[2], v[3] * df[3]); o.z = pk2(v[4] * df[4], v[5] * df[5]); o.w = pk2(v[6] * df[6], v[7] * df[7]);
                *(GAS v4u*)(kt + (size_t)dk * 256 + tok0 + 8 * q) = o;
                o.x = pk2(v[0] * db[0], v[1] * db[1]); o.y = pk2(v[2] * db[2], v[3] * db[3]); o.z = pk2(v[4] * db[4], v[5] * db[5]); o.w = pk2(v[6] * db[6], v[7] * db[7]);
                *(GAS v4u*)(kt + (size_t)(128 + dk) * 256 + tok0 + 8 * q) = o; }
            VM_WAIT(); LDS_WAIT(); __syncthreads();
        }
        {
            mk::SchedOne S; S.has = true; S.u.pm = 0; S.u.pn = 0; S.a = (const char*)(BR + (size_t)c * 256 * 512); S.b = (const char*)(KT + (size_t)c * 65536);
            const pg8::Gemm g{512, 256, 256}; mk::EpiF32 E{KV + (size_t)c * 65536};
            pg8::gemm_phase<mk::EpiF32, mk::SchedOne, false>(ldsl + RING_OFF, g, S, E);
        }
        {
            mk::SchedOne S; S.has = true; S.u.pm = 0; S.u.pn = 0;
            bf16* arc = AR + ((size_t)bh * 4096 + nc * 256) * 512;
            S.a = (const char*)(arc + 256); S.b = (const char*)(K0 + ((size_t)b * 4096 + nc * 256) * 1024 + h * 128);
            const pg8::Gemm g{512, 1024, 128}; mk::EpiP E{arc, l2f, l2b};
            pg8::gemm_phase<mk::EpiP, mk::SchedOne, false>(ldsl + RING_OFF, g, S, E);
        }
        if (bx < 128) {
            const int xb = bx >> 6, xh = (bx >> 4) & 3, qt = bx & 15; const size_t tok0 = (size_t)xb * 4096 + qt * 256;
            mk::SchedOne S; S.has = true; S.u.pm = 0; S.u.pn = 0;
            S.a = (const char*)(XQ + tok0 * 1024 + xh * 256); S.b = (const char*)(MKb + (size_t)xb * 256 * 1024 + xh * 256);
            const pg8::Gemm g{1024, 1024, 256};
            mk::EpiXS E{XP + tok0 * 1024 + xh * 256, xl + tok0 * 16 + xh * 4, ssq_xq + tok0 * 16 + xh * 4, tab + mk::TAB_SSQ_MK + (size_t)xb * 256 * 16 + xh * 4};
            pg8::gemm_phase<mk::EpiXS, mk::SchedOne, false>(ldsl + RING_OFF, g, S, E);
        }
    }
    GRID_BAR();
    {
        for (int e = (vcu * 512 + tid); e < 16 * 65536; e += G * 512) {
            const int bh = e >> 16, r = e & 65535, col = r & 255, h = bh & 7;
            const bool fwd = col < 128; const float dec = pg8::fexp2((fwd ? tab[mk::TAB_L2F + h] : tab[mk::TAB_L2B + h]) * 256.0f);
            const float* kvp = KV + (size_t)bh * 16 * 65536 + r; bf16* brp = BR + ((size_t)bh * 16 * 256 + (r >> 8)) * 512 + 256 + col;
            float kvv[16];
#pragma unroll
            for (int n = 0; n < 16; ++n) kvv[n] = kvp[(size_t)n * 65536];
            float s = 0.f;
            if (fwd) {
#pragma unroll
                for (int n = 0; n < 16; ++n) { brp[(size_t)n * 256 * 512] = (bf16)f2bf(s); s = dec * s + kvv[n]; }
            } else {
#pragma unroll
                for (int n = 15; n >= 0; --n) { brp[(size_t)n * 256 * 512] = (bf16)f2bf(s); s = dec * s + kvv[n]; }
            }
        }
        __syncthreads();
        const int b = bx >> 7, h = (bx >> 4) & 7, i4 = bx & 15;
        na::na_unit(b, h, i4, NAQKV, ssq_naq, ssq_nak, I_rpb, ONA, (char*)lds);
    }
    GRID_BAR();
    {
        const int c = bx, bh = c >> 4, nc = c & 15, b = bh >> 3, h = bh & 7;
        {
            mk::SchedOne S; S.has = true; S.u.pm = 0; S.u.pn = 0;
            S.a = (const char*)(AR + ((size_t)bh * 4096 + nc * 256) * 512); S.b = (const char*)(BR + (size_t)c * 256 * 512);
            const pg8::Gemm g{512, 512, 512};
            const size_t o0 = ((size_t)b * 4096 + nc * 256) * 2048 + h * 256;
            mk::EpiGN E{ORET + o0, RG + o0, I_gn + h * 256};
            pg8::gemm_phase<mk::EpiGN, mk::SchedOne, false>(ldsl + RING_OFF, g, S, E);
        }
        if (bx < 128) {
            const int xb = bx >> 6, xh = (bx >> 4) & 3, qt = bx & 15; const size_t tok0 = (size_t)xb * 4096 + qt * 256;
            mk::SchedOne S; S.has = true; S.u.pm = 0; S.u.pn = 0;
            S.a = (const char*)(XP + tok0 * 1024 + xh * 256); S.b = (const char*)(MVT + (size_t)xh * 256 * 512 + xb * 256);
            const pg8::Gemm g{1024, 512, 256};
            mk::EpiXO E{OMEM + tok0 * 1024 + xh * 256, xl + tok0 * 16 + xh * 4};
            pg8::gemm_phase<mk::EpiXO, mk::SchedOne, false>(ldsl + RING_OFF, g, S, E);
        }
    }
    GRID_BAR();
    {
        mk::SchedGrid S; S.o.init(mk::M, 2048, G, bx);
        { S.A = (const char*)ONA; S.B = (const char*)WnaT; S.ta = 256u * 1024u * 2u; S.tb = 256u * 1024u * 2u; const pg8::Gemm g{1024, 1024, 1024};
          mk::EpiGate<true> E{MERGED, GATES}; pg8::gemm_phase<mk::EpiGate<true>, mk::SchedGrid, false>(ldsl + RING_OFF, g, S, E); }
        { S.A = (const char*)ORET; S.B = (const char*)WretT; S.ta = 256u * 2048u * 2u; S.tb = 256u * 2048u * 2u; const pg8::Gemm g{2048, 2048, 2048};
          mk::EpiGate<false> E{MERGED, GATES + 2048}; pg8::gemm_phase<mk::EpiGate<false>, mk::SchedGrid, false>(ldsl + RING_OFF, g, S, E); }
        { S.A = (const char*)OMEM; S.B = (const char*)WmemT; S.ta = 256u * 1024u * 2u; S.tb = 256u * 1024u * 2u; const pg8::Gemm g{1024, 1024, 1024};
          mk::EpiGate<false> E{MERGED, GATES + 4096}; pg8::gemm_phase<mk::EpiGate<false>, mk::SchedGrid, false>(ldsl + RING_OFF, g, S, E); }
    }
    GRID_BAR();
    {
        mk::SchedGrid S; S.o.init(mk::M, 2048, G, bx); S.A = (const char*)MERGED; S.B = (const char*)WoutT; S.ta = 256u * 2048u * 2u; S.tb = 256u * 2048u * 2u;
        const pg8::Gemm g{2048, 2048, 2048}; mk::EpiWout E{I_x, I_out, X1B, ssq_x1};
        pg8::gemm_phase<mk::EpiWout, mk::SchedGrid, false>(ldsl + RING_OFF, g, S, E);
    }
    GRID_BAR();
    {
        mk::SchedGrid S; S.o.init(mk::M, 8192, G, bx); S.A = (const char*)X1B; S.B = (const char*)Wff1T; S.ta = 256u * 2048u * 2u; S.tb = 256u * 2048u * 2u;
        const pg8::Gemm g{2048, 2048, 2048}; mk::EpiFF1 E{HFF, ssq_x1};
        pg8::gemm_phase<mk::EpiFF1, mk::SchedGrid, true>(ldsl + RING_OFF, g, S, E);
    }
    GRID_BAR();
    {
        mk::SchedGrid S; S.o.init(mk::M, 2048, G, bx); S.A = (const char*)HFF; S.B = (const char*)Wff2T; S.ta = 256u * 8192u * 2u; S.tb = 256u * 8192u * 2u;
        const pg8::Gemm g{8192, 8192, 8192}; mk::EpiFF2 E{I_out};
        pg8::gemm_phase<mk::EpiFF2, mk::SchedGrid, false>(ldsl + RING_OFF, g, S, E);
    }
}

extern "C" void kernel_launch(void* const* d_in, const int* in_sizes, int n_in, void* d_out, int out_size, void* d_ws, size_t ws_size, hipStream_t stream) {
    static int grid = 0;
    if (grid == 0) {
        if (n_in != 21 || out_size != mk::M * mk::D || ws_size < mk::WS_END) { fprintf(stderr, "kernel_launch: unexpected shapes (n_in %d out %d ws %zu); nothing launched\n", n_in, out_size, ws_size); grid = -1; return; }
        int dev = 0, cus = 0;
        if (hipGetDevice(&dev) != hipSuccess || hipDeviceGetAttribute(&cus, hipDeviceAttributeMultiprocessorCount, dev) != hipSuccess) { grid = -1; return; }
        if (hipFuncSetAttribute((const void*)mk_fwd, hipFuncAttributeMaxDynamicSharedMemorySize, LDS_BYTES) != hipSuccess) { fprintf(stderr, "kernel_launch: hipFuncSetAttribute failed\n"); grid = -1; return; }
        (void)hipGetLastError();
        grid = cus;
        if (grid != 256) fprintf(stderr, "kernel_launch: %d CUs; this kernel's unit maps assume 256\n", grid);
    }
    if (grid < 0) return;
    if (hipMemsetAsync((char*)d_ws + mk::WS_CTL, 0, mk::CTL_ZERO_BYTES, stream) != hipSuccess) return;
    Args a{};
    for (int i = 0; i < 21; ++i) a.in[i] = (const float*)d_in[i];
    a.out = (float*)d_out; a.ws = (unsigned char*)d_ws;
    hipLaunchKernelGGL(mk_fwd, dim3(grid), dim3(NWAVES * 64), LDS_BYTES, stream, a);
}
```

Baseline: 1.474 ms.

## Fuse three branch projections into one sub-unit scheduled gemm phase

```diff
diff --git a/kernel.hip b/kernel.hip
--- a/kernel.hip
+++ b/kernel.hip
@@ -16,7 +16,7 @@
 __host__ __device__ __forceinline__ void stage_rc(int b, int& R, int& C) { const int st = b / 1024, sb = b % 1024, swz = sb ^ (((sb >> 9) & 1) << 5); R = (st >> 1) * 16 + swz / 64; C = (st & 1) * 32 + (swz % 64) / 2; }
 __host__ __device__ __forceinline__ int perm32(int rho) { const int n = rho >> 4, i = rho & 15; return 8 * (i >> 2) + 4 * n + (i & 3); }
 
-struct Unit { int pm, pn; };
+struct Unit { int pm, pn, sub; };
 struct Gemm { int lda, ldb, K; };
 
 struct GridOrder {
@@ -26,7 +26,7 @@
         const long L = (long)i * G + c; if (L >= nwg) return false;
         int wgid = (int)L; { const int q = nwg / NXCD, r = nwg % NXCD, xcd = wgid % NXCD, off = wgid / NXCD; wgid = (xcd < r ? xcd * (q + 1) : r * (q + 1) + (xcd - r) * q) + off; }
         const int nig = WGM * nN, gid = wgid / nig, fm = gid * WGM, gsz = (nM - fm) < WGM ? (nM - fm) : WGM;
-        u.pm = fm + ((wgid % nig) % gsz); u.pn = (wgid % nig) / gsz; return true;
+        u.pm = fm + ((wgid % nig) % gsz); u.pn = (wgid % nig) / gsz; u.sub = 0; return true;
     }
 };
 
@@ -37,6 +37,10 @@
 __device__ __forceinline__ void load8(const bf16_t* p, f32x4& v0, f32x4& v1) { const u32x4 w = *(const u32x4*)p;
     v0[0] = __uint_as_float(w.x << 16); v0[1] = __uint_as_float(w.x & 0xffff0000u); v0[2] = __uint_as_float(w.y << 16); v0[3] = __uint_as_float(w.y & 0xffff0000u);
     v1[0] = __uint_as_float(w.z << 16); v1[1] = __uint_as_float(w.z & 0xffff0000u); v1[2] = __uint_as_float(w.w << 16); v1[3] = __uint_as_float(w.w & 0xffff0000u); }
+__device__ __forceinline__ void load8_l2(const bf16_t* p, f32x4& v0, f32x4& v1) { u32x4 w; const unsigned long long a = __hip_atomic_load((const unsigned long long*)p, __ATOMIC_RELAXED, __HIP_MEMORY_SCOPE_AGENT), b = __hip_atomic_load((const unsigned long long*)p + 1, __ATOMIC_RELAXED, __HIP_MEMORY_SCOPE_AGENT);
+    w.x = (unsigned)a; w.y = (unsigned)(a >> 32); w.z = (unsigned)b; w.w = (unsigned)(b >> 32);
+    v0[0] = __uint_as_float(w.x << 16); v0[1] = __uint_as_float(w.x & 0xffff0000u); v0[2] = __uint_as_float(w.y << 16); v0[3] = __uint_as_float(w.y & 0xffff0000u);
+    v1[0] = __uint_as_float(w.z << 16); v1[1] = __uint_as_float(w.z & 0xffff0000u); v1[2] = __uint_as_float(w.w << 16); v1[3] = __uint_as_float(w.w & 0xffff0000u); }
 __device__ __forceinline__ float fexp2(float x) { return __builtin_amdgcn_exp2f(x); }
 __device__ __forceinline__ float frcp(float x) { return __builtin_amdgcn_rcpf(x); }
 __device__ __forceinline__ float sigmoidf_(float x) { return frcp(1.f + fexp2(-1.4426950408889634f * x)); }
@@ -45,7 +49,6 @@
 __device__ __forceinline__ void gemm_phase(PG8_LAS unsigned char* lds, const Gemm g, const Sched& S, const Epi& E) {
     int tid_ = threadIdx.x; asm volatile("" : "+v"(tid_));
     const int tid = tid_, wid = __builtin_amdgcn_readfirstlane(tid >> 6), lane = tid & 63, wr = wid >> 2, wc = wid & 3, fr = lane & 15, fq = lane >> 4;
-    const int K = g.K, nt = K / BK;
     unsigned voffA[2], voffB[2];
 #pragma unroll
     for (int i = 0; i < 2; ++i) { int R, C; stage_rc(tid * 16 + i * 8192, R, C); const int Rb = Epi::PERM ? ((R & ~31) + perm32(R & 31)) : R;
@@ -85,7 +88,7 @@
     PG8_STAGE(PG8_SB(1, 0), cB + kstep, voffB); PG8_STAGE(PG8_SA(1, 0), cA + kstep, voffA); PG8_STAGE(PG8_SB(1, 1), cB + hstepB + kstep, voffB);
     PG8_WAIT_V(6); PG8_BAR;
     for (;;) {
-        const bool has_next = S.next(ui + 1, nxt);
+        const bool has_next = S.next(ui + 1, nxt); const int nt = S.nt(cur, g.K) ;
         const char* nA = cA; const char* nB = cB; if (has_next) S.ptrs(nxt, nA, nB);
         for (int t = 0; t < nt; t += 2) {
             const bool last = (t == nt - 2);
@@ -145,20 +148,22 @@
 constexpr size_t WS_TAB = 6 * MiB + 512 * 1024;
 constexpr int TAB_CS_NAQ = 0, TAB_CS_MK = 128, TAB_L2F = 384, TAB_L2B = 392, TAB_SSQ_MK = 1024;
 constexpr size_t WS_MEMN = 8 * MiB, WS_MK = 10 * MiB, WS_MVT = 11 * MiB;
-constexpr size_t WS_WIN = 16 * MiB, WS_WFF1 = 80 * MiB, WS_WFF2 = 112 * MiB, WS_WRET = 144 * MiB, WS_WOUT = 152 * MiB, WS_WNA = 160 * MiB, WS_WMEM = 164 * MiB, WS_WMKV = 168 * MiB;
+constexpr size_t WS_WIN = 16 * MiB, WS_WFF1 = 80 * MiB, WS_WFF2 = 112 * MiB, WS_WRET = 144 * MiB, WS_WOUT = 152 * MiB, WS_WNM = 160 * MiB  , WS_WMKV = 168 * MiB;
 constexpr size_t WS_NAQKV = 176 * MiB, WS_K0 = 224 * MiB, WS_RG = 240 * MiB, WS_XQ = 272 * MiB, WS_GATES = 288 * MiB;
 constexpr size_t WS_AR = 384 * MiB, WS_BR = 448 * MiB, WS_END = 512 * MiB;
 constexpr size_t WS_KV = WS_WIN;
-constexpr size_t WS_ORET = 16 * MiB, WS_OMEM = 48 * MiB;
+constexpr size_t WS_ORET = 16 * MiB;
 constexpr size_t WS_MERGED = WS_NAQKV;
 constexpr size_t WS_X1B = WS_AR;
 constexpr size_t WS_HFF = 176 * MiB;
-constexpr size_t DO_HN = 0, DO_KT = 0, DO_XP = 32 * MiB, DO_ONA = 48 * MiB;
+constexpr int LDH = 8192;
+constexpr size_t DO_HN = 0, DO_KT = 0, DO_XP = 32 * MiB, DO_ONM = 0;
 
 struct SchedGrid {
     pg8::GridOrder o; const char* A; const char* B; size_t ta, tb;
     __device__ __forceinline__ bool next(int i, Unit& u) const { return o.next(i, u); }
     __device__ __forceinline__ void ptrs(const Unit& u, const char*& a, const char*& b) const { a = A + (size_t)u.pm * ta; b = B + (size_t)u.pn * tb; }
+    __device__ __forceinline__ int nt(const Unit&, int K) const { return K / 64; }
 };
 struct SchedProj {
     pg8::GridOrder o; const char* hn_; const char* wt_;
@@ -166,14 +171,17 @@
     __device__ __forceinline__ void ptrs(const Unit& u, const char*& a, const char*& b) const {
         const char* h = hn_ + (size_t)u.pm * (256u * 2048u * 2u); const char* w = wt_ + (size_t)u.pn * (256u * 2048u * 2u);
         const bool sw = (u.pn >= 20 && u.pn < 28); a = sw ? w : h; b = sw ? h : w; }
+    __device__ __forceinline__ int nt(const Unit&, int K) const { return K / 64; }
 };
 struct SchedOne { bool has; Unit u; const char* a; const char* b;
     __device__ __forceinline__ bool next(int i, Unit& uu) const { if (i != 0 || !has) return false; uu = u; return true; }
     __device__ __forceinline__ void ptrs(const Unit&, const char*& aa, const char*& bb) const { aa = a; bb = b; }
+    __device__ __forceinline__ int nt(const Unit&, int K) const { return K / 64; }
 };
 
 #define MK_ROWS_BEGIN _Pragma("unroll") for (int ai = 0; ai < 2; ++ai) { _Pragma("unroll") for (int m = 0; m < 4; ++m) { const int rl = ai * 128 + wr * 64 + m * 16 + fr;
 #define MK_ROWS_END __builtin_amdgcn_sched_barrier(0); } }
+#define MK_ROWS_END_NB } }
 __device__ __forceinline__ float sq8(const f32x4& a, const f32x4& b) { return (a[0] * a[0] + a[1] * a[1]) + (a[2] * a[2] + a[3] * a[3]) + (b[0] * b[0] + b[1] * b[1]) + (b[2] * b[2] + b[3] * b[3]); }
 __device__ __forceinline__ float red_fq(float s) { s += __shfl_xor(s, 16); s += __shfl_xor(s, 32); return s; }
 
@@ -350,21 +358,30 @@
         const int cw = wc * 32 + 8 * fq;
         MK_ROWS_BEGIN  const f32x4 p = *(const f32x4*)(xl + (size_t)rl * 16); const float il = pg8::frcp((p[0] + p[1]) + (p[2] + p[3]));
 #pragma unroll
-            for (int bj = 0; bj < 2; ++bj) pg8::store8(omem + (size_t)rl * 1024 + bj * 128 + cw, acc[ai][bj][m][0] * il, acc[ai][bj][m][1] * il);  MK_ROWS_END
-    }
-};
-template <bool FIRST> struct EpiGate {
+            for (int bj = 0; bj < 2; ++bj) pg8::store8(omem + (size_t)rl * 2048 + bj * 128 + cw, acc[ai][bj][m][0] * il, acc[ai][bj][m][1] * il);  MK_ROWS_END
+    }
+};
+struct EpiGate4 {
     static constexpr bool PERM = true, AFTER_DRAIN = false;
-    bf16_t* merged; const bf16_t* gate;
+    bf16_t* merged; const bf16_t* gates;
     __device__ __forceinline__ void operator()(const f32x4 (&acc)[2][2][4][2], const Unit& u, int wr, int wc, int fr, int fq) const {
-        const int cw = wc * 32 + 8 * fq;
+        const int cw = wc * 32 + 8 * fq; const bf16_t* gate = gates + u.sub * 2048; const bool first = u.sub == 0;
         MK_ROWS_BEGIN  const size_t row = (size_t)u.pm * 256 + rl;
 #pragma unroll
             for (int bj = 0; bj < 2; ++bj) { const int col = u.pn * 256 + bj * 128 + cw; f32x4 g0, g1; pg8::load8(gate + row * 6144 + col, g0, g1);
                 f32x4 v0 = acc[ai][bj][m][0] * g0, v1 = acc[ai][bj][m][1] * g1;
-                if (!FIRST) { f32x4 t0, t1; pg8::load8(merged + row * 2048 + col, t0, t1); v0 += t0; v1 += t1; }
-                pg8::store8(merged + row * 2048 + col, v0, v1); }  MK_ROWS_END
-    }
+                if (!first) { f32x4 t0, t1; pg8::load8_l2(merged + row * 2048 + col, t0, t1); v0 += t0; v1 += t1; }
+                pg8::store8(merged + row * 2048 + col, v0, v1); }  MK_ROWS_END_NB
+    }
+};
+struct SchedBR {
+    pg8::GridOrder o; const char* onm; const char* oret; const char* wnm; const char* wret;
+    __device__ __forceinline__ bool next(int i, Unit& u) const { if (i >= 3) return false; const bool ok = o.next(0, u); u.sub = i; return ok; }
+    __device__ __forceinline__ void ptrs(const Unit& u, const char*& a, const char*& b) const {
+        const size_t ra = (size_t)u.pm * (256u * 2048u * 2u), rb = (size_t)u.pn * (256u * 2048u * 2u);
+        const bool nm = (u.sub != 1); const size_t co = (u.sub == 2) ? 2048u : 0u;
+        a = (nm ? onm : oret) + ra + co; b = (nm ? wnm : wret) + rb + co; }
+    __device__ __forceinline__ int nt(const Unit& u, int) const { return u.sub == 1 ? 32 : 16; }
 };
 struct EpiWout {
     static constexpr bool PERM = false, AFTER_DRAIN = true;
@@ -395,23 +412,24 @@
             for (int bj = 0; bj < 2; ++bj) { f32x4 v0 = acc[ai][bj][m][0] * r, v1 = acc[ai][bj][m][1] * r;
 #pragma unroll
                 for (int e = 0; e < 4; ++e) { const float a = fmaxf(v0[e], 0.f), b = fmaxf(v1[e], 0.f); v0[e] = a * a; v1[e] = b * b; }
-                pg8::store8(hff + row * 8192 + u.pn * 256 + bj * 128 + cw, v0, v1); }  MK_ROWS_END
+                pg8::store8(hff + row * LDH + u.pn * 256 + bj * 128 + cw, v0, v1); }  MK_ROWS_END
     }
 };
 struct EpiFF2 {
     static constexpr bool PERM = false, AFTER_DRAIN = false;
-    float* out;
+    const float* src; float* out;
     __device__ __forceinline__ void operator()(const f32x4 (&acc)[2][2][4][2], const Unit& u, int wr, int wc, int fr, int fq) const {
         const int col0 = u.pn * 256 + wc * 32 + 4 * fq;
         MK_ROWS_BEGIN  const size_t off = ((size_t)u.pm * 256 + rl) * 2048 + col0;
 #pragma unroll
             for (int bj = 0; bj < 2; ++bj)
 #pragma unroll
-                for (int n = 0; n < 2; ++n) { float* p = out + off + bj * 128 + n * 16; *(f32x4*)p = *(const f32x4*)p + acc[ai][bj][m][n]; }  MK_ROWS_END
+                for (int n = 0; n < 2; ++n) { const size_t o2 = off + bj * 128 + n * 16; *(f32x4*)(out + o2) = *(const f32x4*)(src + o2) + acc[ai][bj][m][n]; }  MK_ROWS_END
     }
 };
 #undef MK_ROWS_BEGIN
 #undef MK_ROWS_END
+#undef MK_ROWS_END_NB
 }
 
 namespace na {
@@ -535,11 +553,11 @@
   float rli[16];
 #pragma unroll
   for (int r = 0; r < 16; ++r) rli[r] = __builtin_amdgcn_rcpf(li_l[crow(r, hi)]);
-  bf16* Ow = ona + ((size_t)b * 4096 + qrow * 64 + 32 * (wid & 1)) * 1024 + h * 128;
+  bf16* Ow = ona + ((size_t)b * 4096 + qrow * 64 + 32 * (wid & 1)) * 2048 + h * 128;
 #pragma unroll
   for (int r = 0; r < 16; ++r) { const int orow = crow(r, hi);
 #pragma unroll
-    for (int d0 = 0; d0 < 4; ++d0) { const float v = o[d0][r] * rli[r]; unsigned u = __float_as_uint(v); u += 0x7fffu + ((u >> 16) & 1u); Ow[(size_t)orow * 1024 + d0 * 32 + r32] = (bf16)(u >> 16); } }
+    for (int d0 = 0; d0 < 4; ++d0) { const float v = o[d0][r] * rli[r]; unsigned u = __float_as_uint(v); u += 0x7fffu + ((u >> 16) & 1u); Ow[(size_t)orow * 2048 + d0 * 32 + r32] = (bf16)(u >> 16); } }
   __syncthreads();
 #undef SLOAD
 #undef SWRITE
@@ -717,8 +735,7 @@
 #define Wff2T ((bf16*)(ws + mk::WS_WFF2))
 #define WretT ((bf16*)(ws + mk::WS_WRET))
 #define WoutT ((bf16*)(ws + mk::WS_WOUT))
-#define WnaT ((bf16*)(ws + mk::WS_WNA))
-#define WmemT ((bf16*)(ws + mk::WS_WMEM))
+#define WnmT ((bf16*)(ws + mk::WS_WNM))
 #define WmkvT ((bf16*)(ws + mk::WS_WMKV))
 #define NAQKV ((bf16*)(ws + mk::WS_NAQKV))
 #define K0 ((bf16*)(ws + mk::WS_K0))
@@ -729,14 +746,13 @@
 #define BR ((bf16*)(ws + mk::WS_BR))
 #define KV ((float*)(ws + mk::WS_KV))
 #define ORET ((bf16*)(ws + mk::WS_ORET))
-#define OMEM ((bf16*)(ws + mk::WS_OMEM))
 #define MERGED ((bf16*)(ws + mk::WS_MERGED))
 #define X1B ((bf16*)(ws + mk::WS_X1B))
 #define HFF ((bf16*)(ws + mk::WS_HFF))
 #define HN ((bf16*)(dob + mk::DO_HN))
 #define KT ((bf16*)(dob + mk::DO_KT))
 #define XP ((bf16*)(dob + mk::DO_XP))
-#define ONA ((bf16*)(dob + mk::DO_ONA))
+#define ONM ((bf16*)(dob + mk::DO_ONM))
     for (int u = tid; u < (LDS_BYTES - LDSCTL_OFF) / 4; u += NWAVES * 64) ((LAS unsigned*)(ldsl + LDSCTL_OFF))[u] = 0u;
     __syncthreads();
     XcdBarrier bar = xcd_barrier_post((unsigned*)(ctl + CW_BAR), MISC + 8);
@@ -745,6 +761,7 @@
     const int gw = vcu * NWAVES + wave, NGW = G * NWAVES;
 
     {
+    {
         for (int i = gw * 64 + lane; i < 4096 * 64; i += NGW * 64) { const int s = i >> 6, f = i & 63;
             const float inv = powf(10000.0f, -(float)f / 64.0f), ang = (float)s * inv; cosT[i] = cosf(ang); sinT[i] = sinf(ang); }
         if (bx == 0) {
@@ -756,6 +773,8 @@
         for (int it = gw; it < 32 * 32; it += NGW) { const int kb = it >> 5, nb = it & 31; p0_item(I_w_mkv, 2048, 64 * kb, 64 * nb, WmkvT, 2048, 64 * nb, 64 * nb + 32, nullptr, scr, lane); }
     }
     GRID_BAR();
+    }
+    {
     if (vcu < 16) {
         mk::SchedOne S; S.has = true; const pg8::Gemm g{2048, 2048, 2048};
         mk::EpiMKV E{MKb, MVT, tab, tab, 0};
@@ -773,12 +792,14 @@
             if (r < I_FF2) { const int kb = r >> 5, nb = r & 31; p0_item(I_w_ff2, 2048, 64 * kb, 64 * nb, Wff2T, 8192, 64 * nb, 64 * nb + 32, nullptr, scr, lane); continue; } r -= I_FF2;
             if (r < I_RET) { const int kb = r >> 5, nb = r & 31; p0_item(I_w_ret, 2048, 64 * kb, 64 * nb, WretT, 2048, 64 * nb, 64 * nb + 32, nullptr, scr, lane); continue; } r -= I_RET;
             if (r < I_OUT) { const int kb = r >> 5, nb = r & 31; p0_item(I_w_out, 2048, 64 * kb, 64 * nb, WoutT, 2048, 64 * nb, 64 * nb + 32, nullptr, scr, lane); continue; } r -= I_OUT;
-            if (r < I_NA) { const int kb = r >> 5, nb = r & 31; p0_item(I_w_na, 2048, 64 * kb, 64 * nb, WnaT, 1024, 64 * nb, 64 * nb + 32, nullptr, scr, lane); continue; } r -= I_NA;
-            { const int kb = r >> 5, nb = r & 31; p0_item(I_w_memb, 2048, 64 * kb, 64 * nb, WmemT, 1024, 64 * nb, 64 * nb + 32, nullptr, scr, lane); }
+            if (r < I_NA) { const int kb = r >> 5, nb = r & 31; p0_item(I_w_na, 2048, 64 * kb, 64 * nb, WnmT, 2048, 64 * nb, 64 * nb + 32, nullptr, scr, lane); continue; } r -= I_NA;
+            { const int kb = r >> 5, nb = r & 31; p0_item(I_w_memb, 2048, 64 * kb, 64 * nb, WnmT + 1024, 2048, 64 * nb, 64 * nb + 32, nullptr, scr, lane); }
         }
         for (int m = gw2; m < mk::M; m += NGW2) rms_row_to_bf16(I_x + (size_t)m * 2048, I_g_mix, HN + (size_t)m * 2048, lane);
     }
     GRID_BAR();
+    }
+    {
     {
         mk::SchedProj S; S.o.init(mk::M, mk::D_IN, G, bx); S.hn_ = (const char*)HN; S.wt_ = (const char*)WinT;
         const pg8::Gemm g{2048, 2048, 2048};
@@ -786,6 +807,8 @@
         pg8::gemm_phase<mk::EpiProj, mk::SchedProj, true>(ldsl + RING_OFF, g, S, E);
     }
     GRID_BAR();
+    }
+    {
     {
         const int c = bx, bh = c >> 4, nc = c & 15, b = bh >> 3, h = bh & 7;
         const float l2f = tab[mk::TAB_L2F + h], l2b = tab[mk::TAB_L2B + h];
@@ -835,6 +858,8 @@
         }
     }
     GRID_BAR();
+    }
+    {
     {
         for (int e = (vcu * 512 + tid); e < 16 * 65536; e += G * 512) {
             const int bh = e >> 16, r = e & 65535, col = r & 255, h = bh & 7;
@@ -853,10 +878,12 @@
             }
         }
         __syncthreads();
-        const int b = bx >> 7, h = (bx >> 4) & 7, i4 = bx & 15;
-        na::na_unit(b, h, i4, NAQKV, ssq_naq, ssq_nak, I_rpb, ONA, (char*)lds);
+        { const int b = bx >> 7, h = (bx >> 4) & 7, i4 = bx & 15;
+        na::na_unit(b, h, i4, NAQKV, ssq_naq, ssq_nak, I_rpb, ONM, (char*)lds); }
     }
     GRID_BAR();
+    }
+    {
     {
         const int c = bx, bh = c >> 4, nc = c & 15, b = bh >> 3, h = bh & 7;
         {
@@ -872,36 +899,45 @@
             mk::SchedOne S; S.has = true; S.u.pm = 0; S.u.pn = 0;
             S.a = (const char*)(XP + tok0 * 1024 + xh * 256); S.b = (const char*)(MVT + (size_t)xh * 256 * 512 + xb * 256);
             const pg8::Gemm g{1024, 512, 256};
-            mk::EpiXO E{OMEM + tok0 * 1024 + xh * 256, xl + tok0 * 16 + xh * 4};
+            mk::EpiXO E{ONM + tok0 * 2048 + 1024 + xh * 256, xl + tok0 * 16 + xh * 4};
             pg8::gemm_phase<mk::EpiXO, mk::SchedOne, false>(ldsl + RING_OFF, g, S, E);
         }
     }
     GRID_BAR();
-    {
-        mk::SchedGrid S; S.o.init(mk::M, 2048, G, bx);
-        { S.A = (const char*)ONA; S.B = (const char*)WnaT; S.ta = 256u * 1024u * 2u; S.tb = 256u * 1024u * 2u; const pg8::Gemm g{1024, 1024, 1024};
-          mk::EpiGate<true> E{MERGED, GATES}; pg8::gemm_phase<mk::EpiGate<true>, mk::SchedGrid, false>(ldsl + RING_OFF, g, S, E); }
-        { S.A = (const char*)ORET; S.B = (const char*)WretT; S.ta = 256u * 2048u * 2u; S.tb = 256u * 2048u * 2u; const pg8::Gemm g{2048, 2048, 2048};
-          mk::EpiGate<false> E{MERGED, GATES + 2048}; pg8::gemm_phase<mk::EpiGate<false>, mk::SchedGrid, false>(ldsl + RING_OFF, g, S, E); }
-        { S.A = (const char*)OMEM; S.B = (const char*)WmemT; S.ta = 256u * 1024u * 2u; S.tb = 256u * 1024u * 2u; const pg8::Gemm g{1024, 1024, 1024};
-          mk::EpiGate<false> E{MERGED, GATES + 4096}; pg8::gemm_phase<mk::EpiGate<false>, mk::SchedGrid, false>(ldsl + RING_OFF, g, S, E); }
+    }
+    {
+    {
+        mk::SchedBR S; S.o.init(mk::M, 2048, G, bx); S.onm = (const char*)ONM; S.oret = (const char*)ORET; S.wnm = (const char*)WnmT; S.wret = (const char*)WretT;
+        const pg8::Gemm g{2048, 2048, 1024}; mk::EpiGate4 E{MERGED, GATES};
+        pg8::gemm_phase<mk::EpiGate4, mk::SchedBR, true>(ldsl + RING_OFF, g, S, E);
     }
     GRID_BAR();
+    }
+    {
     {
         mk::SchedGrid S; S.o.init(mk::M, 2048, G, bx); S.A = (const char*)MERGED; S.B = (const char*)WoutT; S.ta = 256u * 2048u * 2u; S.tb = 256u * 2048u * 2u;
         const pg8::Gemm g{2048, 2048, 2048}; mk::EpiWout E{I_x, I_out, X1B, ssq_x1};
         pg8::gemm_phase<mk::EpiWout, mk::SchedGrid, false>(ldsl + RING_OFF, g, S, E);
     }
     GRID_BAR();
+    }
+    {
     {
         mk::SchedGrid S; S.o.init(mk::M, 8192, G, bx); S.A = (const char*)X1B; S.B = (const char*)Wff1T; S.ta = 256u * 2048u * 2u; S.tb = 256u * 2048u * 2u;
         const pg8::Gemm g{2048, 2048, 2048}; mk::EpiFF1 E{HFF, ssq_x1};
         pg8::gemm_phase<mk::EpiFF1, mk::SchedGrid, true>(ldsl + RING_OFF, g, S, E);
     }
     GRID_BAR();
-    {
-        mk::SchedGrid S; S.o.init(mk::M, 2048, G, bx); S.A = (const char*)HFF; S.B = (const char*)Wff2T; S.ta = 256u * 8192u * 2u; S.tb = 256u * 8192u * 2u;
-        const pg8::Gemm g{8192, 8192, 8192}; mk::EpiFF2 E{I_out};
+    }
+    if (false) {
+        mk::SchedGrid S; S.o.init(mk::M, 2048, G, bx); S.A = (const char*)HFF; S.B = (const char*)Wff2T; S.ta = 256u * (unsigned)mk::LDH * 2u; S.tb = 256u * 8192u * 2u;
+        const pg8::Gemm g{mk::LDH, 8192, 8192}; mk::EpiFF2 E{I_out, KV};
+        pg8::gemm_phase<mk::EpiFF2, mk::SchedGrid, false>(ldsl + RING_OFF, g, S, E);
+        GRID_BAR();
+    }
+    {
+        mk::SchedGrid S; S.o.init(mk::M, 2048, G, bx); S.A = (const char*)HFF; S.B = (const char*)Wff2T; S.ta = 256u * (unsigned)mk::LDH * 2u; S.tb = 256u * 8192u * 2u;
+        const pg8::Gemm g{mk::LDH, 8192, 8192}; mk::EpiFF2 E{I_out, I_out};
         pg8::gemm_phase<mk::EpiFF2, mk::SchedGrid, false>(ldsl + RING_OFF, g, S, E);
     }
 }
```

Result: faster. 1.441 ms (-2.2%).
